# Kernel optimization log

Hardware: AMD Instinct MI355X
Metric: run time of the kernel (lower is better)

Reference implementation:

```python
"""Two-layer hybrid decoder trunk with meta tokens (interleaved + parallel mixers).

Inputs: x (BATCH, SEQ, D_MODEL) float32, positions (BATCH, SEQ) int32, learned meta tokens
(N_META, D_MODEL) and per-layer parameters (stacked over even / odd / all layers).
Output: (BATCH, SEQ, D_MODEL).

Even layers: pre-RMSNorm -> one combined input projection -> [mLSTM matrix-memory heads (chunkwise,
stabilised) || causal conv + RG-LRU channel groups (gated, Griffin style)] -> concat -> one output
projection -> residual. Odd layers: pre-RMSNorm -> one combined input projection -> [multi-head latent
attention (low-rank q / kv, decoupled rotary key, QK-norm) || forgetting attention (cumulative log-forget
bias, QK-norm, no rotary)] -> concat -> one output projection -> residual. Every layer is followed by a
pre-RMSNorm squared-ReLU MLP. 16 meta tokens are prepended and dropped at the end.
"""
import jax, jax.numpy as jnp
from jax import lax

D_MODEL = 1024
BATCH = 8
SEQ = 4096
DEPTH = 2

N_META = 16
EPS = 1e-6
D_FF = 4 * D_MODEL
A_HEADS = 4
A_DQK = D_MODEL // 8
A_DV = D_MODEL // 4
A_CHUNK = 64
B_WIDTH = D_MODEL
B_BLOCKS = 8
B_BLOCK = B_WIDTH // B_BLOCKS
CONV_W = 4
LRU_C = 8.0
C_HEADS = 8
C_Q_LORA = 3 * D_MODEL // 8
C_KV_LORA = D_MODEL // 4
C_NOPE = 64
C_ROPE = 32
C_V = 64
ROPE_THETA = 10000.0
D_HEADS = 8
D_HD = 64
ATT_BLOCK = 128

N_EVEN = (DEPTH + 1) // 2
N_ODD = DEPTH // 2
EVEN_SIZES = (A_HEADS * A_DQK, A_HEADS * A_DQK, A_HEADS * A_DV, A_HEADS * A_DV, A_HEADS, A_HEADS, B_WIDTH, B_WIDTH)
ODD_SIZES = (C_Q_LORA, C_KV_LORA, C_ROPE, D_HEADS * D_HD, D_HEADS * D_HD, D_HEADS * D_HD, D_HEADS)
P_EVEN = sum(EVEN_SIZES)
P_ODD = sum(ODD_SIZES)


def rmsnorm(x, g):
    xf = x.astype(jnp.float32)
    y = xf * lax.rsqrt(jnp.mean(xf * xf, axis=-1, keepdims=True) + EPS) * g.astype(jnp.float32)
    return y.astype(x.dtype)


def split_cols(z, sizes):
    out, start = [], 0
    for s in sizes:
        out.append(z[..., start:start + s])
        start += s
    return out


def pad_time(a, n, value=0.0):
    widths = [(0, 0), (0, 0), (n, 0)] + [(0, 0)] * (a.ndim - 3)
    return jnp.pad(a, widths, constant_values=value)


def to_heads(a, n_heads, d):
    b, t, _ = a.shape
    return a.reshape(b, t, n_heads, d).transpose(0, 2, 1, 3)


def from_heads(a):
    b, h, t, d = a.shape
    return a.transpose(0, 2, 1, 3).reshape(b, t, h * d)


def rope(x, pos):
    half = x.shape[-1] // 2
    freqs = ROPE_THETA ** (-jnp.arange(half, dtype=jnp.float32) / half)
    ang = pos[:, None, :, None].astype(jnp.float32) * freqs
    cos, sin = jnp.cos(ang), jnp.sin(ang)
    xf = x.astype(jnp.float32)
    x1, x2 = xf[..., :half], xf[..., half:]
    return jnp.concatenate([x1 * cos - x2 * sin, x1 * sin + x2 * cos], axis=-1).astype(x.dtype)


def mlstm_chunkwise(q, k, v, logi, logf):
    """Stabilised mLSTM in chunkwise-parallel form.
    q, k: (B, H, Tp, dqk) (k pre-scaled), v: (B, H, Tp, dv), logi / logf: (B, H, Tp) float32.
    Returns h (B, H, Tp, dv) float32 = (C_t q_t) / max(|n_t . q_t|, 1)."""
    bn, nh, tp, dqk = q.shape
    dv = v.shape[-1]
    nc = tp // A_CHUNK

    def chunks(a):
        a = a.astype(jnp.float32).reshape(bn, nh, nc, A_CHUNK, *a.shape[3:])
        return jnp.moveaxis(a, 2, 0)

    causal = jnp.tril(jnp.ones((A_CHUNK, A_CHUNK), dtype=bool))

    def step(carry, inp):
        c_state, n_state, m_state = carry
        qj, kj, vj, ij, fj = inp
        b = jnp.cumsum(fj, axis=-1)
        dmat = jnp.where(causal, b[..., :, None] - b[..., None, :] + ij[..., None, :], -jnp.inf)
        inter = b + m_state[..., None]
        m_row = jnp.maximum(inter, jnp.max(dmat, axis=-1))
        w_intra = jnp.exp(dmat - m_row[..., None])
        w_inter = jnp.exp(inter - m_row)
        s = jnp.einsum('bhtd,bhsd->bhts', qj, kj) * w_intra
        num = (w_inter[..., None] * jnp.einsum('bhtd,bhde->bhte', qj, c_state)
               + jnp.einsum('bhts,bhse->bhte', s, vj))
        den = w_inter * jnp.einsum('bhtd,bhd->bht', qj, n_state) + jnp.sum(s, axis=-1)
        h = num / jnp.maximum(jnp.abs(den), jnp.exp(-m_row))[..., None]
        g = b[..., -1]
        dk = g[..., None] - b + ij
        m_new = jnp.maximum(g + m_state, jnp.max(dk, axis=-1))
        wk = jnp.exp(dk - m_new[..., None])
        sc = jnp.exp(g + m_state - m_new)
        c_new = sc[..., None, None] * c_state + jnp.einsum('bhs,bhsd,bhse->bhde', wk, kj, vj)
        n_new = sc[..., None] * n_state + jnp.einsum('bhs,bhsd->bhd', wk, kj)
        return (c_new, n_new, m_new), h

    init = (jnp.zeros((bn, nh, dqk, dv), jnp.float32),
            jnp.zeros((bn, nh, dqk), jnp.float32),
            jnp.zeros((bn, nh), jnp.float32))
    _, hs = lax.scan(step, init, (chunks(q), chunks(k), chunks(v), chunks(logi), chunks(logf)))
    return jnp.moveaxis(hs, 0, 2).reshape(bn, nh, tp, dv)


def causal_depthwise_conv(x, w, b):
    k, c = w.shape
    y = lax.conv_general_dilated(x, w[:, None, :], window_strides=(1,), padding=[(k - 1, 0)],
                                 dimension_numbers=('NWC', 'WIO', 'NWC'), feature_group_count=c)
    return y + b


def rglru(x, w_a, b_a, w_x, b_x, lam):
    """Real-gated LRU: h_t = a_t h_{t-1} + sqrt(1 - a_t^2) (i_t x_t), a_t = sigmoid(lam)^(c r_t)."""
    bn, t, w = x.shape
    xb = x.reshape(bn, t, B_BLOCKS, B_BLOCK)
    r = jax.nn.sigmoid(jnp.einsum('btgi,gij->btgj', xb, w_a).reshape(bn, t, w) + b_a)
    i = jax.nn.sigmoid(jnp.einsum('btgi,gij->btgj', xb, w_x).reshape(bn, t, w) + b_x)
    log_a = -LRU_C * r.astype(jnp.float32) * jax.nn.softplus(-lam.astype(jnp.float32))
    a = jnp.exp(log_a)
    u = jnp.sqrt(-jnp.expm1(2.0 * log_a)) * (i * x).astype(jnp.float32)

    def combine(left, right):
        a1, u1 = left
        a2, u2 = right
        return a1 * a2, a2 * u1 + u2

    _, h = lax.associative_scan(combine, (a, u), axis=1)
    return h.astype(x.dtype)


def blocked_causal_attention(q, k, v, scale, n_pad, fcum=None):
    """Causal softmax attention swept over ATT_BLOCK-query blocks.
    q, k: (B, H, Tp, dk), v: (B, H, Tp, dv); the first n_pad positions are padding (masked as keys).
    fcum (B, H, Tp): cumulative log forget gates; adds fcum[t] - fcum[s] to logit[t, s]."""
    bn, nh, tp, _ = q.shape
    nb = tp // ATT_BLOCK
    kpos = jnp.arange(tp)
    kvalid = kpos >= n_pad

    def one_block(i):
        start = i * ATT_BLOCK
        qb = lax.dynamic_slice_in_dim(q, start, ATT_BLOCK, axis=2)
        qpos = start + jnp.arange(ATT_BLOCK)
        logits = jnp.einsum('bhqd,bhkd->bhqk', qb, k, preferred_element_type=jnp.float32) * scale
        if fcum is not None:
            fq = lax.dynamic_slice_in_dim(fcum, start, ATT_BLOCK, axis=2)
            logits = logits + (fq[..., :, None] - fcum[..., None, :])
        mask = (kpos[None, :] <= qpos[:, None]) & (kvalid[None, :] | (kpos[None, :] == qpos[:, None]))
        p = jax.nn.softmax(jnp.where(mask, logits, -jnp.inf), axis=-1)
        return jnp.einsum('bhqk,bhkd->bhqd', p.astype(v.dtype), v)

    out = lax.map(one_block, jnp.arange(nb))
    return jnp.moveaxis(out, 0, 2).reshape(bn, nh, tp, v.shape[-1])


def even_mixer(h, ln, w_in, b_if, a_norm_g, conv_w, conv_b, w_ra, b_ra, w_rx, b_rx, lam, w_out):
    bn, t, _ = h.shape
    z = rmsnorm(h, ln) @ w_in
    q, k, v, o, ig, fg, xb, gb = split_cols(z, EVEN_SIZES)
    q = to_heads(q, A_HEADS, A_DQK)
    k = to_heads(k, A_HEADS, A_DQK) * (A_DQK ** -0.5)
    v = to_heads(v, A_HEADS, A_DV)
    gates = (jnp.concatenate([ig, fg], axis=-1) + b_if).astype(jnp.float32)
    logi = gates[..., :A_HEADS].transpose(0, 2, 1)
    logf = jax.nn.log_sigmoid(gates[..., A_HEADS:]).transpose(0, 2, 1)
    pad = A_CHUNK - N_META
    ha = mlstm_chunkwise(pad_time(q, pad), pad_time(k, pad), pad_time(v, pad),
                         pad_time(logi, pad, -jnp.inf), pad_time(logf, pad))[:, :, pad:]
    ha = rmsnorm(ha.astype(h.dtype), a_norm_g) * jax.nn.sigmoid(to_heads(o, A_HEADS, A_DV))
    xc = causal_depthwise_conv(xb, conv_w, conv_b)
    hb = rglru(xc, w_ra, b_ra, w_rx, b_rx, lam) * jax.nn.gelu(gb)
    return jnp.concatenate([from_heads(ha), hb], axis=-1) @ w_out


def odd_mixer(h, pos_full, ln, w_in, b_f, g_qa, g_kva, w_uq, w_ukv, g_qn, g_qr, g_kn, g_kr,
              g_fq, g_fk, w_out):
    bn, t, _ = h.shape
    z = rmsnorm(h, ln) @ w_in
    cq, ckv, kr, fq, fk, fv, ff = split_cols(z, ODD_SIZES)
    pad = ATT_BLOCK - N_META
    q = to_heads(rmsnorm(cq, g_qa) @ w_uq, C_HEADS, C_NOPE + C_ROPE)
    kv = to_heads(rmsnorm(ckv, g_kva) @ w_ukv, C_HEADS, C_NOPE + C_V)
    q_nope = rmsnorm(q[..., :C_NOPE], g_qn)
    q_rope = rope(rmsnorm(q[..., C_NOPE:], g_qr), pos_full)
    k_nope = rmsnorm(kv[..., :C_NOPE], g_kn)
    k_rope = rope(rmsnorm(kr, g_kr)[:, None], pos_full)
    q_mla = jnp.concatenate([q_nope, q_rope], axis=-1)
    k_mla = jnp.concatenate([k_nope, jnp.broadcast_to(k_rope, (bn, C_HEADS, t, C_ROPE))], axis=-1)
    v_mla = kv[..., C_NOPE:]
    hc = blocked_causal_attention(pad_time(q_mla, pad), pad_time(k_mla, pad), pad_time(v_mla, pad),
                                  (C_NOPE + C_ROPE) ** -0.5, pad)[:, :, pad:]
    qf = rmsnorm(to_heads(fq, D_HEADS, D_HD), g_fq)
    kf = rmsnorm(to_heads(fk, D_HEADS, D_HD), g_fk)
    vf = to_heads(fv, D_HEADS, D_HD)
    logf = jax.nn.log_sigmoid((ff + b_f).astype(jnp.float32)).transpose(0, 2, 1)
    fcum = jnp.cumsum(pad_time(logf, pad), axis=-1)
    hd = blocked_causal_attention(pad_time(qf, pad), pad_time(kf, pad), pad_time(vf, pad),
                                  D_HD ** -0.5, pad, fcum)[:, :, pad:]
    return jnp.concatenate([from_heads(hc), from_heads(hd)], axis=-1) @ w_out


def sqrelu_mlp(h, ln, w1, w2):
    return jnp.square(jax.nn.relu(rmsnorm(h, ln) @ w1)) @ w2


def setup_inputs(seed: int = 0) -> dict:
    key = jax.random.key(seed)
    ks = iter(jax.random.split(key, 48))
    nrm = lambda shape, s: jax.random.normal(next(ks), shape, jnp.float32) * s
    gain = lambda shape: 1.0 + nrm(shape, 0.02)
    ne, no = N_EVEN, N_ODD
    x = jax.random.normal(next(ks), (BATCH, SEQ, D_MODEL), jnp.float32)
    positions = (jnp.arange(SEQ, dtype=jnp.int32)[None, :]
                 + jax.random.randint(next(ks), (BATCH, 1), 0, 1024, dtype=jnp.int32))
    meta = nrm((N_META, D_MODEL), 1.0)
    ev_ln = gain((ne, D_MODEL))
    ev_w_in = nrm((ne, D_MODEL, P_EVEN), D_MODEL ** -0.5)
    ev_b_if = jnp.concatenate([nrm((ne, A_HEADS), 0.1),
                               3.0 + 3.0 * jax.random.uniform(next(ks), (ne, A_HEADS))], axis=-1)
    ev_a_norm = gain((ne, A_DV))
    ev_conv_w = nrm((ne, CONV_W, B_WIDTH), CONV_W ** -0.5)
    ev_conv_b = nrm((ne, B_WIDTH), 0.01)
    ev_w_ra = nrm((ne, B_BLOCKS, B_BLOCK, B_BLOCK), B_BLOCK ** -0.5)
    ev_b_ra = nrm((ne, B_WIDTH), 0.01)
    ev_w_rx = nrm((ne, B_BLOCKS, B_BLOCK, B_BLOCK), B_BLOCK ** -0.5)
    ev_b_rx = nrm((ne, B_WIDTH), 0.01)
    a0 = jax.random.uniform(next(ks), (ne, B_WIDTH), jnp.float32, 0.9, 0.999)
    s0 = a0 ** (1.0 / LRU_C)
    ev_lam = jnp.log(s0) - jnp.log1p(-s0)
    ev_w_out = nrm((ne, A_HEADS * A_DV + B_WIDTH, D_MODEL), (A_HEADS * A_DV + B_WIDTH) ** -0.5)
    od_ln = gain((no, D_MODEL))
    od_w_in = nrm((no, D_MODEL, P_ODD), D_MODEL ** -0.5)
    od_b_f = 2.0 + nrm((no, D_HEADS), 0.5)
    od_g_qa = gain((no, C_Q_LORA))
    od_g_kva = gain((no, C_KV_LORA))
    od_w_uq = nrm((no, C_Q_LORA, C_HEADS * (C_NOPE + C_ROPE)), C_Q_LORA ** -0.5)
    od_w_ukv = nrm((no, C_KV_LORA, C_HEADS * (C_NOPE + C_V)), C_KV_LORA ** -0.5)
    od_g_qn = gain((no, C_NOPE))
    od_g_qr = gain((no, C_ROPE))
    od_g_kn = gain((no, C_NOPE))
    od_g_kr = gain((no, C_ROPE))
    od_g_fq = gain((no, D_HD))
    od_g_fk = gain((no, D_HD))
    od_w_out = nrm((no, C_HEADS * C_V + D_HEADS * D_HD, D_MODEL), (C_HEADS * C_V + D_HEADS * D_HD) ** -0.5)
    mlp_ln = gain((DEPTH, D_MODEL))
    w_ff1 = nrm((DEPTH, D_MODEL, D_FF), D_MODEL ** -0.5)
    w_ff2 = nrm((DEPTH, D_FF, D_MODEL), D_FF ** -0.5)
    return {"x": x, "positions": positions, "meta": meta,
            "ev_ln": ev_ln, "ev_w_in": ev_w_in, "ev_b_if": ev_b_if, "ev_a_norm": ev_a_norm,
            "ev_conv_w": ev_conv_w, "ev_conv_b": ev_conv_b, "ev_w_ra": ev_w_ra, "ev_b_ra": ev_b_ra,
            "ev_w_rx": ev_w_rx, "ev_b_rx": ev_b_rx, "ev_lam": ev_lam, "ev_w_out": ev_w_out,
            "od_ln": od_ln, "od_w_in": od_w_in, "od_b_f": od_b_f, "od_g_qa": od_g_qa,
            "od_g_kva": od_g_kva, "od_w_uq": od_w_uq, "od_w_ukv": od_w_ukv, "od_g_qn": od_g_qn,
            "od_g_qr": od_g_qr, "od_g_kn": od_g_kn, "od_g_kr": od_g_kr, "od_g_fq": od_g_fq,
            "od_g_fk": od_g_fk, "od_w_out": od_w_out,
            "mlp_ln": mlp_ln, "w_ff1": w_ff1, "w_ff2": w_ff2}


def reference(x, positions, meta,
              ev_ln, ev_w_in, ev_b_if, ev_a_norm, ev_conv_w, ev_conv_b, ev_w_ra, ev_b_ra,
              ev_w_rx, ev_b_rx, ev_lam, ev_w_out,
              od_ln, od_w_in, od_b_f, od_g_qa, od_g_kva, od_w_uq, od_w_ukv, od_g_qn, od_g_qr,
              od_g_kn, od_g_kr, od_g_fq, od_g_fk, od_w_out,
              mlp_ln, w_ff1, w_ff2):
    bn = x.shape[0]
    h = jnp.concatenate([jnp.broadcast_to(meta.astype(x.dtype), (bn, N_META, D_MODEL)), x], axis=1)
    meta_pos = jnp.broadcast_to(jnp.arange(N_META, dtype=jnp.int32)[None, :], (bn, N_META))
    pos_full = jnp.concatenate([meta_pos, positions + N_META], axis=1)
    for layer in range(DEPTH):
        if layer % 2 == 0:
            e = layer // 2
            h = h + even_mixer(h, ev_ln[e], ev_w_in[e], ev_b_if[e], ev_a_norm[e], ev_conv_w[e],
                               ev_conv_b[e], ev_w_ra[e], ev_b_ra[e], ev_w_rx[e], ev_b_rx[e],
                               ev_lam[e], ev_w_out[e])
        else:
            o = layer // 2
            h = h + odd_mixer(h, pos_full, od_ln[o], od_w_in[o], od_b_f[o], od_g_qa[o], od_g_kva[o],
                              od_w_uq[o], od_w_ukv[o], od_g_qn[o], od_g_qr[o], od_g_kn[o],
                              od_g_kr[o], od_g_fq[o], od_g_fk[o], od_w_out[o])
        h = h + sqrelu_mlp(h, mlp_ln[layer], w_ff1[layer], w_ff2[layer])
    return h[:, N_META:]
```

## Files before the change

kernel.hip:

```cpp
#include <hip/hip_runtime.h>
#include <hip/hip_cooperative_groups.h>
#include <cstdio>
#include <cstdint>
namespace cg = cooperative_groups;
namespace pg8 {
#define PG8_LAS __attribute__((address_space(3)))
typedef unsigned short bf16_t;
typedef short bf16x8 __attribute__((ext_vector_type(8)));
typedef float f32x4 __attribute__((ext_vector_type(4)));
typedef unsigned u32x4 __attribute__((ext_vector_type(4)));
constexpr int BM = 256, BK = 64, HALF = 128, HTB = HALF * BK * 2  , STAGE_BYTES = 8 * HTB, NXCD = 8, WGM = 8;

__host__ __device__ __forceinline__ int lds_byte(int r, int c) { const int st = (r >> 4) * 2 + (c >> 5), rr = r & 15, cc = c & 31, ob = rr * 64 + cc * 2; return st * 1024 + (ob ^ (((ob >> 9) & 1) << 5)); }
__host__ __device__ __forceinline__ void stage_rc(int b, int& R, int& C) { const int st = b / 1024, sb = b % 1024, swz = sb ^ (((sb >> 9) & 1) << 5); R = (st >> 1) * 16 + swz / 64; C = (st & 1) * 32 + (swz % 64) / 2; }
__host__ __device__ __forceinline__ int perm32(int rho) { const int n = rho >> 4, i = rho & 15; return 8 * (i >> 2) + 4 * n + (i & 3); }

struct Unit { int pm, pn; };
struct Gemm { const bf16_t* A; const bf16_t* Bt; int M, N, K, lda, ldb; };

struct StaticOrder {
    int nM, nN, nwg, G, c;
    __host__ __device__ void init(int M, int N, int G_, int c_) { nM = M / BM; nN = N / BM; nwg = nM * nN; G = G_; c = c_; }
    __host__ __device__ bool next(int i, Unit& u) const {
        const long L = (long)i * G + c; if (L >= nwg) return false;
        int wgid = (int)L; { const int q = nwg / NXCD, r = nwg % NXCD, xcd = wgid % NXCD, off = wgid / NXCD; wgid = (xcd < r ? xcd * (q + 1) : r * (q + 1) + (xcd - r) * q) + off; }
        const int nig = WGM * nN, gid = wgid / nig, fm = gid * WGM, gsz = (nM - fm) < WGM ? (nM - fm) : WGM;
        u.pm = fm + ((wgid % nig) % gsz); u.pn = (wgid % nig) / gsz; return true;
    }
    __device__ __forceinline__ void a_ready(const Unit&) const {}
    __device__ __forceinline__ void done(const Unit&) const {}
};
}
using pg8::bf16_t; using pg8::bf16x8; using pg8::f32x4;
#define DEVI __device__ __forceinline__

constexpr int T = 4112, NB = 8, M = NB * T, MP = 33024, NT = 512;
constexpr float EPS = 1e-6f;
constexpr float LOG2E = 1.4426950408889634f;

struct Params {
  const float *x; const int* pos; const float* meta;
  const float *ev_ln, *ev_w_in, *ev_b_if, *ev_a_norm, *ev_conv_w, *ev_conv_b, *ev_w_ra, *ev_b_ra, *ev_w_rx, *ev_b_rx, *ev_lam, *ev_w_out;
  const float *od_ln, *od_w_in, *od_b_f, *od_g_qa, *od_g_kva, *od_w_uq, *od_w_ukv, *od_g_qn, *od_g_qr, *od_g_kn, *od_g_kr, *od_g_fq, *od_g_fk, *od_w_out;
  const float *mlp_ln, *w_ff1, *w_ff2;
  float* out; unsigned char* ws;
};

constexpr size_t OFF_WINE  = 0;
constexpr size_t OFF_WOUTE = OFF_WINE + (size_t)5376 * 1024 * 2;
constexpr size_t OFF_FF1   = OFF_WOUTE + (size_t)1024 * 2048 * 2;
constexpr size_t OFF_FF2   = OFF_FF1 + (size_t)2 * 4096 * 1024 * 2;
constexpr size_t OFF_WINO  = OFF_FF2 + (size_t)2 * 4096 * 1024 * 2;
constexpr size_t OFF_WUQ   = OFF_WINO + (size_t)2304 * 1024 * 2;
constexpr size_t OFF_WUKV  = OFF_WUQ + (size_t)768 * 384 * 2;
constexpr size_t OFF_WOUTO = OFF_WUKV + (size_t)1024 * 256 * 2;
constexpr size_t OFF_WRA   = OFF_WOUTO + (size_t)1024 * 1024 * 2;
constexpr size_t OFF_WRX   = OFF_WRA + 262144;
constexpr size_t OFF_HMETA = OFF_WRX + 262144;
constexpr size_t OFF_GATES = OFF_HMETA + 524288;
constexpr size_t OFF_CTR   = OFF_GATES + (size_t)MP * 8 * 4;
constexpr size_t OFF_BAR   = OFF_CTR + 256;
constexpr size_t OFF_SS    = OFF_BAR + 14336;
constexpr size_t OFF_XN    = OFF_SS + (size_t)3 * MP * 4;
constexpr size_t OFF_Z     = OFF_XN + (size_t)MP * 1024 * 2;
constexpr int LDZE = 5120;
constexpr int LDZO = 2304;
constexpr size_t OFF_QRAW  = OFF_Z + (size_t)MP * LDZO * 2;
constexpr size_t OFF_KVRAW = OFF_QRAW + (size_t)MP * 768 * 2;
constexpr size_t OFF_KR    = OFF_KVRAW + (size_t)MP * 1024 * 2;
constexpr size_t OFF_ROPE  = OFF_KR + (size_t)MP * 32 * 2;
constexpr size_t OFF_FCUM  = OFF_ROPE + (size_t)MP * 32 * 4;
constexpr size_t OFF_YO    = OFF_FCUM + (size_t)64 * T * 4 + 256;
constexpr size_t OFF_SLAB  = (size_t)512 * 1024 * 1024 - (size_t)16 * 128 * 1024 * 4;

constexpr int HALF_LDS = 69632, SMEM_BYTES = 2 * HALF_LDS;

DEVI unsigned pk_bf16(float lo, float hi) { unsigned r; asm("v_cvt_pk_bf16_f32 %0, %1, %2" : "=v"(r) : "v"(lo), "v"(hi)); return r; }
DEVI float bf_lo(unsigned u) { return __uint_as_float(u << 16); }
DEVI float bf_hi(unsigned u) { return __uint_as_float(u & 0xffff0000u); }
DEVI float bf2f(bf16_t v) { return __uint_as_float(((unsigned)v) << 16); }
DEVI bf16_t f2bf(float f) { return (bf16_t)(pk_bf16(f, 0.f) & 0xffffu); }
DEVI int otid() { int t = threadIdx.x; asm volatile("" : "+v"(t)); return t; }
DEVI int obid() { int t = blockIdx.x; asm volatile("" : "+s"(t)); return t; }
DEVI float wave_sum(float v) { for (int o = 32; o; o >>= 1) v += __shfl_xor(v, o); return v; }
DEVI float sigmoidf_(float x) { return __builtin_amdgcn_rcpf(1.0f + __builtin_amdgcn_exp2f(-x * LOG2E)); }
DEVI float logsigmoidf_(float x) { return fminf(x, 0.f) - 0.6931471805599453f * __builtin_amdgcn_logf(1.0f + __builtin_amdgcn_exp2f(-fabsf(x) * LOG2E)); }
DEVI float neg_expm1_small(float x) { float q = 1.0f / 5040.0f; q = q * x + 1.0f / 720.0f; q = q * x + 1.0f / 120.0f; q = q * x + 1.0f / 24.0f; q = q * x + 1.0f / 6.0f; q = q * x + 0.5f; q = q * x + 1.0f; return -x * q; }
DEVI float* hrow(const Params& p, int r) {
  const int b = r / T, t = r - b * T;
  return t < 16 ? (float*)(p.ws + OFF_HMETA) + (size_t)(b * 16 + t) * 1024 : p.out + ((size_t)b * 4096 + (t - 16)) * 1024;
}
DEVI const float* xrow(const Params& p, int r) { const int b = r / T, t = r - b * T; return t < 16 ? p.meta + (size_t)t * 1024 : p.x + ((size_t)b * 4096 + (t - 16)) * 1024; }
DEVI bf16x8 mk8(uint2 a, uint2 b) { union { uint4 u; bf16x8 v; } c; c.u = make_uint4(a.x, a.y, b.x, b.y); return c.v; }
DEVI bf16x8 mk8u(uint4 a) { union { uint4 u; bf16x8 v; } c; c.u = a; return c.v; }
#define LBAR() do { asm volatile("s_waitcnt lgkmcnt(0)" ::: "memory"); __builtin_amdgcn_s_barrier(); asm volatile("" ::: "memory"); } while (0)
#define HBAR() do { asm volatile("s_waitcnt lgkmcnt(0)" ::: "memory"); hgen += 4u; \
    if (lane == 0) { (void)__hip_atomic_fetch_add(hcnt, 1u, __ATOMIC_RELAXED, __HIP_MEMORY_SCOPE_WORKGROUP); \
      while (__hip_atomic_load(hcnt, __ATOMIC_RELAXED, __HIP_MEMORY_SCOPE_WORKGROUP) < hgen) __builtin_amdgcn_s_sleep(1); } \
    asm volatile("" ::: "memory"); } while (0)
#define MFMA(a, b, c) __builtin_amdgcn_mfma_f32_16x16x32_bf16((a), (b), (c), 0, 0, 0)


namespace pg8 {
template <int ACT> struct EpiZ {
    static constexpr bool PERM = true, AFTER_DRAIN = false;
    bf16_t* O; int ldo; int gate0; float* gates; const float* ss;
    __device__ __forceinline__ void operator()(const f32x4 (&acc)[2][2][4][2], const Unit& u, int wr, int wc, int fr, int fq) const {
        const int row0 = u.pm * BM + wr * 64 + fr, col0 = u.pn * BM + wc * 32 + 8 * fq;
#pragma unroll
        for (int ai = 0; ai < 2; ++ai)
#pragma unroll
            for (int m = 0; m < 4; ++m) { const int row = row0 + ai * HALF + m * 16;
                const float rsc = ss ? rsqrtf(ss[row] * (1.0f / 1024.0f) + EPS) : 1.0f;
#pragma unroll
                for (int bj = 0; bj < 2; ++bj) { const int col = col0 + bj * HALF; f32x4 v0 = acc[ai][bj][m][0] * rsc, v1 = acc[ai][bj][m][1] * rsc;
                    if (ACT == 1) {
#pragma unroll
                        for (int j = 0; j < 4; ++j) { const float a = fmaxf(v0[j], 0.f), b = fmaxf(v1[j], 0.f); v0[j] = a * a; v1[j] = b * b; } }
                    if (col < gate0) { u32x4 w; w.x = pk_bf16(v0[0], v0[1]); w.y = pk_bf16(v0[2], v0[3]); w.z = pk_bf16(v1[0], v1[1]); w.w = pk_bf16(v1[2], v1[3]); *(u32x4*)(O + (size_t)row * ldo + col) = w; }
                    else if (col < gate0 + 8) { float* gp = gates + (size_t)row * 8; *(f32x4*)gp = v0; *(f32x4*)(gp + 4) = v1; } } }
    }
};
template <bool FIRST> struct EpiRes {
    static constexpr bool PERM = false, AFTER_DRAIN = false;
    const Params* p; float* ss; bf16_t* hb;
    __device__ __forceinline__ void operator()(const f32x4 (&acc)[2][2][4][2], const Unit& u, int wr, int wc, int fr, int fq) const {
        const int row0 = u.pm * BM + wr * 64 + fr, col0 = u.pn * BM + wc * 32 + 4 * fq;
#pragma unroll
        for (int ai = 0; ai < 2; ++ai)
#pragma unroll
            for (int m = 0; m < 4; ++m) { const int row = row0 + ai * HALF + m * 16;
                float sq = 0.f;
                if (row < M) { float* hp = hrow(*p, row) + col0; const float* sp = FIRST ? xrow(*p, row) + col0 : hp;
#pragma unroll
                    for (int bj = 0; bj < 2; ++bj)
#pragma unroll
                        for (int n = 0; n < 2; ++n) { f32x4 h = *(const f32x4*)(sp + bj * HALF + n * 16); h += acc[ai][bj][m][n]; *(f32x4*)(hp + bj * HALF + n * 16) = h;
                            if (ss) { sq += (h[0] * h[0] + h[1] * h[1]) + (h[2] * h[2] + h[3] * h[3]);
                                uint2 w; w.x = pk_bf16(h[0], h[1]); w.y = pk_bf16(h[2], h[3]); *(uint2*)(hb + (size_t)row * 1024 + col0 + bj * HALF + n * 16) = w; } } }
                if (ss) { sq += __shfl_xor(sq, 16); sq += __shfl_xor(sq, 32);
                    if (fq == 0 && row < M) (void)__hip_atomic_fetch_add(ss + row, sq, __ATOMIC_RELAXED, __HIP_MEMORY_SCOPE_AGENT); } }
    }
};

struct EpiSlab {
    static constexpr bool PERM = false, AFTER_DRAIN = false;
    float* slab; int ks;
    __device__ __forceinline__ void operator()(const f32x4 (&acc)[2][2][4][2], const Unit& u, int wr, int wc, int fr, int fq) const {
        const int col0 = u.pn * BM + wc * 32 + 4 * fq;
#pragma unroll
        for (int m = 0; m < 4; ++m) { float* sp = slab + ((size_t)(ks * 128 + wr * 64 + m * 16 + fr)) * 1024 + col0;
#pragma unroll
            for (int bj = 0; bj < 2; ++bj)
#pragma unroll
                for (int n = 0; n < 2; ++n) *(f32x4*)(sp + bj * HALF + n * 16) = acc[0][bj][m][n]; }
    }
};
struct TailOrder {
    int c, n, pm;
    __device__ __forceinline__ bool next(int i, Unit& u) const { if (i != 0 || c >= n) return false; u.pm = pm; u.pn = c & 3; return true; }
    __device__ __forceinline__ void a_ready(const Unit&) const {}
    __device__ __forceinline__ void done(const Unit&) const {}
};
template <class Epi, class Sched, bool ALIGN_EPI = false, bool SP2 = false>
__device__ __forceinline__ void gemm_phase(PG8_LAS unsigned char* lds, const Gemm g, const Sched& S, const Epi& E) {
    const int tid = otid(), wid = __builtin_amdgcn_readfirstlane(tid >> 6), lane = tid & 63, wr = wid >> 2, wc = wid & 3, fr = lane & 15, fq = lane >> 4;
    const int K = g.K, nt = K / BK;
    unsigned voffA[2], voffB[2];
#pragma unroll
    for (int i = 0; i < 2; ++i) { int R, C; stage_rc(tid * 16 + i * 8192, R, C); const int Rb = Epi::PERM ? ((R & ~31) + perm32(R & 31)) : R;
        voffA[i] = (unsigned)(R * g.lda + C) * 2u; voffB[i] = (unsigned)(Rb * g.ldb + C) * 2u; }
    const size_t kstep = (size_t)(BK * 2);
    const size_t hstepA = (size_t)HALF * g.lda * 2, hstepB = (size_t)HALF * g.ldb * 2;
    const size_t tstepA = 2 * hstepA, tstepB = 2 * hstepB;
    const unsigned ldsw = (unsigned)wid * 1024u;
    const int aoff = lds_byte(wr * 64 + fr, fq * 8), boff = lds_byte(wc * 32 + fr, fq * 8);
#define PG8_SA(b, h) (((b) * 2 + (h)) * HTB)
#define PG8_SB(b, h) ((4 + (b) * 2 + (h)) * HTB)
#define PG8_STAGE(bufoff, gbase, voff) do { _Pragma("unroll") for (int _i = 0; _i < 2; ++_i) \
        __builtin_amdgcn_global_load_lds((const unsigned*)((const char*)(gbase) + (voff)[_i]), (PG8_LAS unsigned*)(lds + (bufoff) + ldsw + _i * 8192), 16, 0, 0); } while (0)
#define PG8_LDA(dst, b, h) do { _Pragma("unroll") for (int m = 0; m < 4; ++m) _Pragma("unroll") for (int k = 0; k < 2; ++k) dst[m][k] = *(const PG8_LAS bf16x8*)(lds + PG8_SA(b, h) + aoff + m * 2048 + k * 1024); } while (0)
#define PG8_LDB(dst, b, h) do { _Pragma("unroll") for (int n = 0; n < 2; ++n) _Pragma("unroll") for (int k = 0; k < 2; ++k) dst[n][k] = *(const PG8_LAS bf16x8*)(lds + PG8_SB(b, h) + boff + n * 2048 + k * 1024); } while (0)
#define PG8_MMA(ai, bj, At, Bt) do { __builtin_amdgcn_s_setprio(1); _Pragma("unroll") for (int m = 0; m < 4; ++m) _Pragma("unroll") for (int n = 0; n < 2; ++n) _Pragma("unroll") for (int k = 0; k < 2; ++k) \
        acc[ai][bj][m][n] = __builtin_amdgcn_mfma_f32_16x16x32_bf16(Bt[n][k], At[m][k], acc[ai][bj][m][n], 0, 0, 0); __builtin_amdgcn_s_setprio(0); } while (0)
#define PG8_WAIT_V(n) asm volatile("s_waitcnt vmcnt(" #n ")" ::: "memory")
#define PG8_WAIT_L(n) asm volatile("s_waitcnt lgkmcnt(" #n ")" ::: "memory")
#define PG8_BAR __builtin_amdgcn_s_barrier()
#define PG8_SCHED __builtin_amdgcn_sched_barrier(0)
    Unit cur, nxt; int ui = 0;
    if (!S.next(0, cur)) return;
    f32x4 acc[2][2][4][2];
#pragma unroll
    for (int a = 0; a < 2; ++a)
#pragma unroll
        for (int b = 0; b < 2; ++b)
#pragma unroll
            for (int m = 0; m < 4; ++m)
#pragma unroll
                for (int n = 0; n < 2; ++n) acc[a][b][m][n] = (f32x4){0.f, 0.f, 0.f, 0.f};
    bf16x8 At[4][2], B0[2][2], B1[2][2];
    const char* cA = (const char*)g.A + (size_t)cur.pm * tstepA; const char* cB = (const char*)g.Bt + (size_t)cur.pn * tstepB;
    S.a_ready(cur);
    if constexpr (SP2) {
        PG8_STAGE(PG8_SB(0, 0), cB, voffB); PG8_STAGE(PG8_SB(0, 1), cB + hstepB, voffB); PG8_STAGE(PG8_SA(0, 0), cA, voffA); PG8_STAGE(PG8_SA(0, 1), cA + hstepA, voffA);
        if (wr == 1) PG8_BAR;
        PG8_WAIT_V(2); PG8_BAR;
        PG8_STAGE(PG8_SB(1, 0), cB + kstep, voffB); PG8_STAGE(PG8_SA(1, 0), cA + kstep, voffA); PG8_STAGE(PG8_SB(1, 1), cB + hstepB + kstep, voffB);
        PG8_WAIT_V(6); PG8_BAR;
    } else {
        PG8_STAGE(PG8_SB(0, 0), cB, voffB); PG8_STAGE(PG8_SA(0, 0), cA, voffA); PG8_STAGE(PG8_SB(0, 1), cB + hstepB, voffB); PG8_STAGE(PG8_SA(0, 1), cA + hstepA, voffA);
        if (wr == 1) PG8_BAR;
        PG8_WAIT_V(4); PG8_BAR;
        PG8_STAGE(PG8_SB(1, 0), cB + kstep, voffB); PG8_STAGE(PG8_SA(1, 0), cA + kstep, voffA); PG8_STAGE(PG8_SB(1, 1), cB + hstepB + kstep, voffB);
        PG8_WAIT_V(6); PG8_BAR;
    }
    for (;;) {
        const bool has_next = S.next(ui + 1, nxt);
        const char* nA = has_next ? (const char*)g.A + (size_t)nxt.pm * tstepA : cA; const char* nB = has_next ? (const char*)g.Bt + (size_t)nxt.pn * tstepB : cB;
        for (int t = 0; t < nt; t += 2) {
            const bool last = (t == nt - 2);
            const char* a1 = cA + (size_t)(t + 1) * kstep;
            const char* a2 = last ? nA : cA + (size_t)(t + 2) * kstep; const char* b2 = last ? nB : cB + (size_t)(t + 2) * kstep;
            const char* a3 = a2 + kstep; const char* b3 = b2 + kstep;
            if (last && has_next) S.a_ready(nxt);
            if constexpr (SP2) {
            PG8_LDB(B0, 0, 0); PG8_LDB(B1, 0, 1); PG8_SCHED; PG8_LDA(At, 0, 0); PG8_STAGE(PG8_SA(1, 1), a1 + hstepA, voffA);
            PG8_WAIT_V(8); PG8_WAIT_L(0); PG8_BAR; PG8_MMA(0, 0, At, B0); PG8_MMA(0, 1, At, B1); PG8_BAR; PG8_SCHED;
            PG8_LDA(At, 0, 1); PG8_STAGE(PG8_SB(0, 0), b2, voffB); PG8_STAGE(PG8_SB(0, 1), b2 + hstepB, voffB); PG8_STAGE(PG8_SA(0, 0), a2, voffA);
            PG8_WAIT_V(8); PG8_WAIT_L(0); PG8_BAR; PG8_MMA(1, 0, At, B0); PG8_MMA(1, 1, At, B1); PG8_BAR; PG8_SCHED;
            PG8_LDB(B0, 1, 0); PG8_LDB(B1, 1, 1); PG8_SCHED; PG8_LDA(At, 1, 0); PG8_STAGE(PG8_SA(0, 1), a2 + hstepA, voffA);
            PG8_WAIT_V(8); PG8_WAIT_L(0); PG8_BAR; PG8_MMA(0, 0, At, B0); PG8_MMA(0, 1, At, B1); PG8_BAR; PG8_SCHED;
            PG8_LDA(At, 1, 1); PG8_STAGE(PG8_SB(1, 0), b3, voffB); PG8_STAGE(PG8_SB(1, 1), b3 + hstepB, voffB); PG8_STAGE(PG8_SA(1, 0), a3, voffA);
            PG8_WAIT_V(8); PG8_WAIT_L(0); PG8_BAR; PG8_MMA(1, 0, At, B0); PG8_MMA(1, 1, At, B1); PG8_BAR; PG8_SCHED;
            } else {
            PG8_LDB(B0, 0, 0); PG8_SCHED; PG8_LDA(At, 0, 0); PG8_STAGE(PG8_SA(1, 1), a1 + hstepA, voffA);
            PG8_WAIT_L(8); PG8_BAR; PG8_WAIT_L(0); PG8_MMA(0, 0, At, B0); PG8_BAR; PG8_SCHED;
            PG8_LDB(B1, 0, 1); PG8_STAGE(PG8_SB(0, 0), b2, voffB);
            PG8_BAR; PG8_WAIT_L(0); PG8_MMA(0, 1, At, B1); PG8_BAR;
            PG8_LDA(At, 0, 1); PG8_STAGE(PG8_SA(0, 0), a2, voffA);
            PG8_BAR; PG8_WAIT_L(0); PG8_MMA(1, 0, At, B0); PG8_BAR; PG8_SCHED;
            PG8_STAGE(PG8_SB(0, 1), b2 + hstepB, voffB);
            PG8_WAIT_V(6); PG8_BAR; PG8_MMA(1, 1, At, B1); PG8_BAR;
            PG8_LDB(B0, 1, 0); PG8_SCHED; PG8_LDA(At, 1, 0); PG8_STAGE(PG8_SA(0, 1), a2 + hstepA, voffA);
            PG8_WAIT_L(8); PG8_BAR; PG8_WAIT_L(0); PG8_MMA(0, 0, At, B0); PG8_BAR; PG8_SCHED;
            PG8_LDB(B1, 1, 1); PG8_STAGE(PG8_SB(1, 0), b3, voffB);
            PG8_BAR; PG8_WAIT_L(0); PG8_MMA(0, 1, At, B1); PG8_BAR;
            PG8_LDA(At, 1, 1); PG8_STAGE(PG8_SA(1, 0), a3, voffA);
            PG8_BAR; PG8_WAIT_L(0); PG8_MMA(1, 0, At, B0); PG8_BAR; PG8_SCHED;
            PG8_STAGE(PG8_SB(1, 1), b3 + hstepB, voffB);
            PG8_WAIT_V(6); PG8_BAR; PG8_MMA(1, 1, At, B1); PG8_BAR;
            }
        }
        if constexpr (ALIGN_EPI) { if (wr == 0) PG8_BAR; }
        if constexpr (!Epi::AFTER_DRAIN) { E(acc, cur, wr, wc, fr, fq); S.done(cur); }
        if (!has_next) break;
#pragma unroll
        for (int a = 0; a < 2; ++a)
#pragma unroll
            for (int b = 0; b < 2; ++b)
#pragma unroll
                for (int m = 0; m < 4; ++m)
#pragma unroll
                    for (int n = 0; n < 2; ++n) acc[a][b][m][n] = (f32x4){0.f, 0.f, 0.f, 0.f};
        cur = nxt; cA = nA; cB = nB; ++ui;
        if constexpr (ALIGN_EPI) { if (wr == 1) PG8_BAR; }
    }
    PG8_WAIT_V(0);
    if constexpr (!ALIGN_EPI) { if (wr == 0) PG8_BAR; }
    PG8_BAR;
    if constexpr (Epi::AFTER_DRAIN) { E.fused(acc, cur, wr, wc, fr, fq, lds, wid, lane); S.done(cur); }
#undef PG8_SA
#undef PG8_SB
#undef PG8_STAGE
#undef PG8_LDA
#undef PG8_LDB
#undef PG8_MMA
#undef PG8_WAIT_V
#undef PG8_WAIT_L
#undef PG8_BAR
#undef PG8_SCHED
}
}
__device__ __forceinline__ void wconv(unsigned char* lds, const float* __restrict__ src, bf16_t* __restrict__ dst, int K, int Nsrc, int Ndst, int mode, int nbatch, const float* __restrict__ rg = nullptr) {
  float* tile = (float*)lds;
  const int tid = otid();
  const int tk = K >> 6, tn = Ndst >> 6, per = tk * tn, total = per * nbatch;
  for (int it = obid(); it < total; it += gridDim.x) {
    const int bi = it / per, rem = it - bi * per, kt = rem / tn, nt = rem - kt * tn;
    const float* s = src + (size_t)bi * K * Nsrc; bf16_t* d = dst + (size_t)bi * Ndst * K;
    const int nn = tid & 63, dcol = nt * 64 + nn;
    int scol; float scale = 1.f;
    if (mode == 0) scol = dcol < Nsrc ? dcol : -1;
    else {
      if (dcol < 2048) { scol = dcol; if (dcol >= 512 && dcol < 1024) scale = 0.08838834764831845f; }
      else if (dcol < 3072) scol = dcol - 2048 + 3080;
      else if (dcol < 4096) scol = dcol - 3072 + 2048;
      else if (dcol < 5120) scol = dcol - 4096 + 4104;
      else if (dcol < 5128) scol = dcol - 5120 + 3072;
      else scol = -1;
    }
    __syncthreads();
#pragma unroll
    for (int i = 0; i < 8; ++i) {
      const int kk = (tid >> 6) + 8 * i;
      float v = 0.f; if (scol >= 0) { v = s[(size_t)(kt * 64 + kk) * Nsrc + scol] * scale; if (rg) v *= rg[(size_t)bi * K + kt * 64 + kk]; }
      tile[kk * 65 + nn] = v;
    }
    __syncthreads();
    {
      const int q = tid, n2 = q >> 3, kc = q & 7;
      float v[8];
#pragma unroll
      for (int j = 0; j < 8; ++j) v[j] = tile[(kc * 8 + j) * 65 + n2];
      uint4 w = make_uint4(pk_bf16(v[0], v[1]), pk_bf16(v[2], v[3]), pk_bf16(v[4], v[5]), pk_bf16(v[6], v[7]));
      *(uint4*)(d + (size_t)(nt * 64 + n2) * K + kt * 64 + kc * 8) = w;
    }
  }
  __syncthreads();
}

__device__ __forceinline__ void norm_phase(const Params& p, const float* __restrict__ gain, int mode, int nslab) {
  const int tid = otid(); const int lane = tid & 63, wave = (obid() * NT + tid) >> 6, nw = gridDim.x * (NT / 64);
  bf16_t* xn = (bf16_t*)(p.ws + OFF_XN);
  auto srcrow = [&](int r) -> const float* {
    if (mode == 1 || (mode == 2 && r >= 32768)) return xrow(p, r);
    return hrow(p, r); };
  float4 v[4], vn[4];
  if (wave < M) { const float* src = srcrow(wave);
#pragma unroll
    for (int i = 0; i < 4; ++i) vn[i] = *(const float4*)(src + i * 256 + lane * 4); }
  for (int r = wave; r < M; r += nw) {
    float* hp = hrow(p, r);
#pragma unroll
    for (int i = 0; i < 4; ++i) v[i] = vn[i];
    if (r + nw < M) { const float* src = srcrow(r + nw);
#pragma unroll
      for (int i = 0; i < 4; ++i) vn[i] = *(const float4*)(src + i * 256 + lane * 4); }
    if (nslab > 0 && r >= 32768) {
      const float* sl = (const float*)(p.ws + OFF_SLAB) + (size_t)(r - 32768) * 1024 + lane * 4;
      for (int sI = 0; sI < nslab; ++sI)
#pragma unroll
        for (int i = 0; i < 4; ++i) { const float4 a = *(const float4*)(sl + (size_t)sI * 131072 + i * 256); v[i].x += a.x; v[i].y += a.y; v[i].z += a.z; v[i].w += a.w; }
#pragma unroll
      for (int i = 0; i < 4; ++i) *(float4*)(hp + i * 256 + lane * 4) = v[i];
    }
    float ss = 0.f;
#pragma unroll
    for (int i = 0; i < 4; ++i) ss += v[i].x * v[i].x + v[i].y * v[i].y + v[i].z * v[i].z + v[i].w * v[i].w;
    ss = wave_sum(ss);
    const float rs = rsqrtf(ss * (1.0f / 1024.0f) + EPS);
#pragma unroll
    for (int i = 0; i < 4; ++i) {
      const float4 g = *(const float4*)(gain + i * 256 + lane * 4);
      uint2 w; w.x = pk_bf16(v[i].x * rs * g.x, v[i].y * rs * g.y); w.y = pk_bf16(v[i].z * rs * g.z, v[i].w * rs * g.w);
      *(uint2*)(xn + (size_t)r * 1024 + i * 256 + lane * 4) = w;
    }
  }
}

__device__ __forceinline__ void mlstm_item(const Params& p, unsigned char* lds, int item, const int tid, unsigned* hcnt, unsigned& hgen) {
  const int w = tid >> 6, lane = tid & 63, fr = lane & 15, fq = lane >> 4;
  const int sl = item & 7, hh = (item >> 3) & 3, b = item >> 5;
  bf16_t* Z = (bf16_t*)(p.ws + OFF_Z);
  const float* GE = (const float*)(p.ws + OFF_GATES);
  bf16_t* Qs = (bf16_t*)lds;
  bf16_t* Ks = Qs + 64 * 136;
  bf16_t* Kt = Ks + 64 * 136;
  bf16_t* Vt = Kt + 128 * 72;
  bf16_t* Ct = Vt + 32 * 72;
  float* fv = (float*)(Ct + 32 * 136);
  float *rowt = fv, *cols = fv + 64, *winter = fv + 128, *emr = fv + 192, *wkv = fv + 256, *denv = fv + 320, *qn = fv + 384, *nv = fv + 448, *scal = fv + 576;
  const float bI = p.ev_b_if[hh], bF = p.ev_b_if[4 + hh];
  f32x4 Cacc[2][2];
#pragma unroll
  for (int i = 0; i < 2; ++i)
#pragma unroll
    for (int j = 0; j < 2; ++j) Cacc[i][j] = (f32x4){0.f, 0.f, 0.f, 0.f};
  float m_state = 0.f;
  HBAR();
  if (tid < 128) nv[tid] = 0.f;
  uint4 rqA[4], rkA[4], rvA, rqB[4], rkB[4], rvB; float giA = 0.f, gfA = 0.f, giB = 0.f, gfB = 0.f;
  auto prefetch = [&](int c, uint4 (&rq)[4], uint4 (&rk)[4], uint4& rv, float& gi, float& gf) {
#pragma unroll
    for (int i = 0; i < 4; ++i) {
      const int tok = 64 * c - 48 + lane;
      if (tok >= 0) { const bf16_t* s = Z + (size_t)(b * T + tok) * LDZE + hh * 128 + (4 * w + i) * 8; rq[i] = *(const uint4*)s; rk[i] = *(const uint4*)(s + 512); }
      else { rq[i] = make_uint4(0, 0, 0, 0); rk[i] = make_uint4(0, 0, 0, 0); }
    }
    { const int tok = 64 * c - 48 + lane;
      if (tok >= 0) rv = *(const uint4*)(Z + (size_t)(b * T + tok) * LDZE + 1024 + hh * 256 + sl * 32 + w * 8); else rv = make_uint4(0, 0, 0, 0); }
    if (w == 0) { const int tok = 64 * c - 48 + lane; if (tok >= 0) { gi = GE[(size_t)(b * T + tok) * 8 + hh]; gf = GE[(size_t)(b * T + tok) * 8 + 4 + hh]; } }
  };
  prefetch(0, rqA, rkA, rvA, giA, gfA); prefetch(1, rqB, rkB, rvB, giB, gfB);
  auto chunk_step = [&](const int c, uint4 (&rq)[4], uint4 (&rk)[4], uint4& rv, float& gi, float& gf) {
    if (w == 0) {
      const bool valid = (c > 0) || (lane >= 48);
      const float lf = valid ? logsigmoidf_(gf + bF) : 0.f;
      const float li = valid ? gi + bI : -INFINITY;
      float bb = lf;
#pragma unroll
      for (int o = 1; o < 64; o <<= 1) { const float t = __shfl_up(bb, o); if (lane >= o) bb += t; }
      const float g = __shfl(bb, 63);
      const float cs = li - bb;
      float pm = cs;
#pragma unroll
      for (int o = 1; o < 64; o <<= 1) { const float t = __shfl_up(pm, o); if (lane >= o) pm = fmaxf(pm, t); }
      const float pmax = __shfl(pm, 63);
      const float inter = bb + m_state, mrow = fmaxf(inter, bb + pm);
      rowt[lane] = bb - mrow; cols[lane] = cs; winter[lane] = __expf(inter - mrow); emr[lane] = __expf(-mrow);
      const float m_new = fmaxf(g + m_state, g + pmax);
      wkv[lane] = __expf(g + cs - m_new);
      if (lane == 0) scal[0] = __expf(g + m_state - m_new);
      m_state = m_new;
    }
#pragma unroll
    for (int i = 0; i < 4; ++i) { *(uint4*)(Qs + lane * 136 + (4 * w + i) * 8) = rq[i]; *(uint4*)(Ks + lane * 136 + (4 * w + i) * 8) = rk[i]; }
    { const unsigned vv[4] = {rv.x, rv.y, rv.z, rv.w};
#pragma unroll
      for (int j = 0; j < 4; ++j) { Vt[(w * 8 + 2 * j) * 72 + lane] = (bf16_t)(vv[j] & 0xffffu); Vt[(w * 8 + 2 * j + 1) * 72 + lane] = (bf16_t)(vv[j] >> 16); } }
#pragma unroll
    for (int dt = 0; dt < 2; ++dt)
#pragma unroll
      for (int et = 0; et < 2; ++et) { uint2 wv; wv.x = pk_bf16(Cacc[dt][et][0], Cacc[dt][et][1]); wv.y = pk_bf16(Cacc[dt][et][2], Cacc[dt][et][3]);
        *(uint2*)(Ct + (16 * et + fr) * 136 + 16 * (2 * w + dt) + 4 * fq) = wv; }
    HBAR();
#pragma unroll
    for (int i = 0; i < 4; ++i) {
      const float wks = wkv[lane];
      const unsigned kk[4] = {rk[i].x, rk[i].y, rk[i].z, rk[i].w};
#pragma unroll
      for (int j = 0; j < 4; ++j) { const unsigned pr = pk_bf16(bf_lo(kk[j]) * wks, bf_hi(kk[j]) * wks);
        Kt[((4 * w + i) * 8 + 2 * j) * 72 + lane] = (bf16_t)(pr & 0xffffu); Kt[((4 * w + i) * 8 + 2 * j + 1) * 72 + lane] = (bf16_t)(pr >> 16); }
    }
    if (c + 2 < 65) prefetch(c + 2, rq, rk, rv, gi, gf);
    f32x4 S[4];
#pragma unroll
    for (int st = 0; st < 4; ++st) S[st] = (f32x4){0.f, 0.f, 0.f, 0.f};
#pragma unroll
    for (int ks = 0; ks < 4; ++ks) {
      const bf16x8 bq = *(const bf16x8*)(Qs + (16 * w + fr) * 136 + 32 * ks + 8 * fq);
#pragma unroll
      for (int st = 0; st < 4; ++st) if (st <= w) { const bf16x8 ak = *(const bf16x8*)(Ks + (16 * st + fr) * 136 + 32 * ks + 8 * fq); S[st] = MFMA(ak, bq, S[st]); }
    }
    const float rt = rowt[16 * w + fr];
    float dsum = 0.f;
#pragma unroll
    for (int st = 0; st < 4; ++st)
#pragma unroll
      for (int r = 0; r < 4; ++r) {
        const int s = 16 * st + 4 * fq + r, t = 16 * w + fr;
        float v = 0.f; if (st <= w && s <= t) v = S[st][r] * __expf(rt + cols[s]);
        S[st][r] = v; dsum += v;
      }
    dsum += __shfl_xor(dsum, 16); dsum += __shfl_xor(dsum, 32);
    if (fq == 0) denv[16 * w + fr] = dsum;
    bf16x8 pa[2];
#pragma unroll
    for (int k2 = 0; k2 < 2; ++k2) { uint2 lo, hi; lo.x = pk_bf16(S[2 * k2][0], S[2 * k2][1]); lo.y = pk_bf16(S[2 * k2][2], S[2 * k2][3]);
      hi.x = pk_bf16(S[2 * k2 + 1][0], S[2 * k2 + 1][1]); hi.y = pk_bf16(S[2 * k2 + 1][2], S[2 * k2 + 1][3]); pa[k2] = mk8(lo, hi); }
    {
      const int t = tid >> 2, part = tid & 3; float s = 0.f;
#pragma unroll
      for (int j = 0; j < 4; ++j) { const uint4 qv = *(const uint4*)(Qs + t * 136 + part * 32 + j * 8); const float* np = nv + part * 32 + j * 8;
        s += bf_lo(qv.x) * np[0] + bf_hi(qv.x) * np[1] + bf_lo(qv.y) * np[2] + bf_hi(qv.y) * np[3] + bf_lo(qv.z) * np[4] + bf_hi(qv.z) * np[5] + bf_lo(qv.w) * np[6] + bf_hi(qv.w) * np[7]; }
      s += __shfl_xor(s, 1); s += __shfl_xor(s, 2);
      if (part == 0) qn[t] = s;
    }
    HBAR();
    f32x4 intra[2], inter[2];
#pragma unroll
    for (int et = 0; et < 2; ++et) { intra[et] = (f32x4){0.f, 0.f, 0.f, 0.f}; inter[et] = (f32x4){0.f, 0.f, 0.f, 0.f}; }
#pragma unroll
    for (int k2 = 0; k2 < 2; ++k2) if (2 * k2 <= w) {
#pragma unroll
      for (int et = 0; et < 2; ++et) {
        const uint2 v0 = *(const uint2*)(Vt + (16 * et + fr) * 72 + 32 * k2 + 4 * fq), v1 = *(const uint2*)(Vt + (16 * et + fr) * 72 + 32 * k2 + 16 + 4 * fq);
        intra[et] = MFMA(pa[k2], mk8(v0, v1), intra[et]);
      }
    }
#pragma unroll
    for (int kd = 0; kd < 4; ++kd) {
      const bf16x8 aq = *(const bf16x8*)(Qs + (16 * w + fr) * 136 + 32 * kd + 8 * fq);
#pragma unroll
      for (int et = 0; et < 2; ++et) { const bf16x8 cb = *(const bf16x8*)(Ct + (16 * et + fr) * 136 + 32 * kd + 8 * fq); inter[et] = MFMA(aq, cb, inter[et]); }
    }
#pragma unroll
    for (int r = 0; r < 4; ++r) {
      const int tl = 16 * w + 4 * fq + r, tok = 64 * c - 48 + tl;
      const float wi = winter[tl], dn = wi * qn[tl] + denv[tl], dd = fmaxf(fabsf(dn), emr[tl]), inv = 1.0f / dd;
      if (tok >= 0) {
#pragma unroll
        for (int et = 0; et < 2; ++et) Z[(size_t)(b * T + tok) * LDZE + 1024 + hh * 256 + sl * 32 + 16 * et + fr] = f2bf((wi * inter[et][r] + intra[et][r]) * inv);
      }
    }
    const float sc = scal[0];
#pragma unroll
    for (int dt = 0; dt < 2; ++dt)
#pragma unroll
      for (int et = 0; et < 2; ++et) {
        f32x4 a = Cacc[dt][et] * sc;
#pragma unroll
        for (int ks = 0; ks < 2; ++ks) { const bf16x8 ak = *(const bf16x8*)(Kt + (16 * (2 * w + dt) + fr) * 72 + 32 * ks + 8 * fq); const bf16x8 vb = *(const bf16x8*)(Vt + (16 * et + fr) * 72 + 32 * ks + 8 * fq); a = MFMA(ak, vb, a); }
        Cacc[dt][et] = a;
      }
    if (tid < 128) { float s = 0.f;
#pragma unroll
      for (int j = 0; j < 8; ++j) { const uint4 kv = *(const uint4*)(Kt + tid * 72 + j * 8); s += bf_lo(kv.x) + bf_hi(kv.x) + bf_lo(kv.y) + bf_hi(kv.y) + bf_lo(kv.z) + bf_hi(kv.z) + bf_lo(kv.w) + bf_hi(kv.w); }
      nv[tid] = sc * nv[tid] + s; }
    HBAR();
  };
  for (int c = 0; c < 65; c += 2) {
    chunk_step(c, rqA, rkA, rvA, giA, gfA);
    if (c + 1 < 65) chunk_step(c + 1, rqB, rkB, rvB, giB, gfB);
  }
}

__device__ __forceinline__ void rglru_item(const Params& p, unsigned char* lds, int item, const int tid, unsigned* hcnt, unsigned& hgen) {
  const int w = tid >> 6, lane = tid & 63, fr = lane & 15, fq = lane >> 4;
  const int q4 = item & 3, g = (item >> 2) & 7, b = item >> 5;
  bf16_t* Z = (bf16_t*)(p.ws + OFF_Z);
  bf16_t* raw = (bf16_t*)lds;
  bf16_t* xcA = raw + 67 * 136;
  float* xcF = (float*)(xcA + 64 * 136);
  float* aS = xcF + 2112;
  float* uS = aS + 2112;
  float* cw = uS + 2112;
  float* segP = cw + 640;
  float* segL = segP + 256;
  float* hst = segL + 256;
  HBAR();
  for (int i = tid; i < 640; i += 256) { const int k = i >> 7, c = i & 127; cw[i] = k < 4 ? p.ev_conv_w[k * 1024 + g * 128 + c] : p.ev_conv_b[g * 128 + c]; }
  if (tid < 204) ((unsigned*)raw)[tid] = 0u;
  if (tid < 64) hst[tid] = 0.f;
  const bf16_t* WA = (const bf16_t*)(p.ws + OFF_WRA) + (size_t)g * 16384;
  const bf16_t* WX = (const bf16_t*)(p.ws + OFF_WRX) + (size_t)g * 16384;
  bf16x8 wa[2][4], wx[2][4]; float ba[2], bx[2], sp[2];
#pragma unroll
  for (int nt = 0; nt < 2; ++nt) {
    const int jc = q4 * 32 + 16 * nt + fr, cgi = g * 128 + jc;
#pragma unroll
    for (int kk = 0; kk < 4; ++kk) { wa[nt][kk] = *(const bf16x8*)(WA + jc * 128 + 32 * kk + 8 * fq); wx[nt][kk] = *(const bf16x8*)(WX + jc * 128 + 32 * kk + 8 * fq); }
    ba[nt] = p.ev_b_ra[cgi]; bx[nt] = p.ev_b_rx[cgi]; sp[nt] = log1pf(__expf(-p.ev_lam[cgi]));
  }
  const int prow = tid >> 4, pch = tid & 15;
  uint4 rx[4];
  auto prefetch = [&](int ti) {
#pragma unroll
    for (int i = 0; i < 4; ++i) { const int t = 64 * ti + prow + 16 * i;
      if (t < T) rx[i] = *(const uint4*)(Z + (size_t)(b * T + t) * LDZE + 2048 + g * 128 + pch * 8); else rx[i] = make_uint4(0, 0, 0, 0); }
  };
  prefetch(0);
  int cur = 0;
  for (int ti = 0; ti < 65; ++ti) {
    HBAR();
#pragma unroll
    for (int i = 0; i < 4; ++i) *(uint4*)(raw + (3 + prow + 16 * i) * 136 + pch * 8) = rx[i];
    HBAR();
    {
      const int tr = tid >> 2, cp = tid & 3;
#pragma unroll
      for (int c8 = 0; c8 < 4; ++c8) {
        const int c0 = cp * 32 + c8 * 8; float o[8];
#pragma unroll
        for (int j = 0; j < 8; ++j) o[j] = cw[512 + c0 + j];
#pragma unroll
        for (int k = 0; k < 4; ++k) { const uint4 xv = *(const uint4*)(raw + (tr + k) * 136 + c0); const float* wp = cw + k * 128 + c0;
          o[0] += wp[0] * bf_lo(xv.x); o[1] += wp[1] * bf_hi(xv.x); o[2] += wp[2] * bf_lo(xv.y); o[3] += wp[3] * bf_hi(xv.y);
          o[4] += wp[4] * bf_lo(xv.z); o[5] += wp[5] * bf_hi(xv.z); o[6] += wp[6] * bf_lo(xv.w); o[7] += wp[7] * bf_hi(xv.w); }
        *(uint4*)(xcA + tr * 136 + c0) = make_uint4(pk_bf16(o[0], o[1]), pk_bf16(o[2], o[3]), pk_bf16(o[4], o[5]), pk_bf16(o[6], o[7]));
        if (cp == q4) {
#pragma unroll
          for (int j = 0; j < 8; ++j) xcF[tr * 33 + c8 * 8 + j] = o[j]; }
      }
    }
    HBAR();
    if (tid < 192) ((unsigned*)raw)[(tid >> 6) * 68 + (tid & 63)] = ((unsigned*)raw)[(64 + (tid >> 6)) * 68 + (tid & 63)];
    if (ti + 1 < 65) prefetch(ti + 1);
    bf16_t gbv[8];
    { const int j = tid & 31, seg = tid >> 5;
#pragma unroll
      for (int k = 0; k < 8; ++k) { const int t = 64 * ti + 8 * seg + k; gbv[k] = t < T ? Z[(size_t)(b * T + t) * LDZE + 4096 + g * 128 + q4 * 32 + j] : (bf16_t)0; } }
    {
      f32x4 R[2], I[2];
#pragma unroll
      for (int nt = 0; nt < 2; ++nt) { R[nt] = (f32x4){0.f, 0.f, 0.f, 0.f}; I[nt] = (f32x4){0.f, 0.f, 0.f, 0.f}; }
#pragma unroll
      for (int kk = 0; kk < 4; ++kk) { const bf16x8 ax = *(const bf16x8*)(xcA + (16 * w + fr) * 136 + 32 * kk + 8 * fq);
#pragma unroll
        for (int nt = 0; nt < 2; ++nt) { R[nt] = MFMA(ax, wa[nt][kk], R[nt]); I[nt] = MFMA(ax, wx[nt][kk], I[nt]); } }
#pragma unroll
      for (int nt = 0; nt < 2; ++nt)
#pragma unroll
        for (int r = 0; r < 4; ++r) {
          const int t = 16 * w + 4 * fq + r, jl = 16 * nt + fr;
          const float rg = sigmoidf_(R[nt][r] + ba[nt]), ig = sigmoidf_(I[nt][r] + bx[nt]);
          const float la = -8.0f * rg * sp[nt];
          aS[t * 33 + jl] = __builtin_amdgcn_exp2f(la * LOG2E);
          const float x2 = 2.0f * la, om = x2 > -0.25f ? neg_expm1_small(x2) : 1.0f - __builtin_amdgcn_exp2f(x2 * LOG2E);
          uS[t * 33 + jl] = __builtin_amdgcn_sqrtf(om) * (ig * xcF[t * 33 + jl]);
        }
    }
    HBAR();
    const int j = tid & 31, seg = tid >> 5;
    float Lk[8], Pk[8];
    { float P = 1.f, L = 0.f;
#pragma unroll
      for (int k = 0; k < 8; ++k) { const float a = aS[(8 * seg + k) * 33 + j], u = uS[(8 * seg + k) * 33 + j]; L = a * L + u; P = a * P; Lk[k] = L; Pk[k] = P; }
      segP[seg * 32 + j] = P; segL[seg * 32 + j] = L; }
    HBAR();
    { float hin = hst[cur * 32 + j];
#pragma unroll
      for (int s = 0; s < 7; ++s) if (s < seg) hin = segP[s * 32 + j] * hin + segL[s * 32 + j];
#pragma unroll
      for (int k = 0; k < 8; ++k) {
        const float hv = Lk[k] + Pk[k] * hin; const int t = 64 * ti + 8 * seg + k;
        if (k == 7 && seg == 7) hst[(cur ^ 1) * 32 + j] = hv;
        if (t < T) { bf16_t* gp = Z + (size_t)(b * T + t) * LDZE + 4096 + g * 128 + q4 * 32 + j; const float x = bf2f(gbv[k]);
          const float ge = x * sigmoidf_(1.5957691216057308f * (x + 0.044715f * x * x * x)); *gp = f2bf(hv * ge); }
      }
    }
    cur ^= 1;
  }
}

__device__ __forceinline__ void anorm_phase(const Params& p) {
  const int tid = otid(); const int lane = tid & 63, wave = (obid() * NT + tid) >> 6, nw = gridDim.x * (NT / 64);
  bf16_t* Z = (bf16_t*)(p.ws + OFF_Z);
  for (int r = wave; r < M; r += nw) {
    bf16_t* zr = Z + (size_t)r * LDZE;
    const uint4 h0 = *(const uint4*)(zr + 1024 + 16 * lane), h1 = *(const uint4*)(zr + 1024 + 16 * lane + 8);
    const uint4 o0 = *(const uint4*)(zr + 3072 + 16 * lane), o1 = *(const uint4*)(zr + 3072 + 16 * lane + 8);
    const unsigned hu[8] = {h0.x, h0.y, h0.z, h0.w, h1.x, h1.y, h1.z, h1.w}, ou[8] = {o0.x, o0.y, o0.z, o0.w, o1.x, o1.y, o1.z, o1.w};
    float hv[16], ov[16]; float ss = 0.f;
#pragma unroll
    for (int i = 0; i < 8; ++i) { hv[2 * i] = bf_lo(hu[i]); hv[2 * i + 1] = bf_hi(hu[i]); ov[2 * i] = bf_lo(ou[i]); ov[2 * i + 1] = bf_hi(ou[i]); ss += hv[2 * i] * hv[2 * i] + hv[2 * i + 1] * hv[2 * i + 1]; }
    ss += __shfl_xor(ss, 1); ss += __shfl_xor(ss, 2); ss += __shfl_xor(ss, 4); ss += __shfl_xor(ss, 8);
    const float rs = rsqrtf(ss * (1.0f / 256.0f) + EPS);
    const float* gp = p.ev_a_norm + ((16 * lane) & 255);
    unsigned res[8];
#pragma unroll
    for (int i = 0; i < 8; ++i) res[i] = pk_bf16(hv[2 * i] * rs * gp[2 * i] * sigmoidf_(ov[2 * i]), hv[2 * i + 1] * rs * gp[2 * i + 1] * sigmoidf_(ov[2 * i + 1]));
    *(uint4*)(zr + 3072 + 16 * lane) = make_uint4(res[0], res[1], res[2], res[3]);
    *(uint4*)(zr + 3072 + 16 * lane + 8) = make_uint4(res[4], res[5], res[6], res[7]);
  }
}

__device__ __forceinline__ void oddprep_phase(const Params& p) {
  const int tid = otid(); const int lane = tid & 63, wave = (obid() * NT + tid) >> 6, nw = gridDim.x * (NT / 64);
  bf16_t* Zo = (bf16_t*)(p.ws + OFF_Z);
  float* G = (float*)(p.ws + OFF_GATES);
  bf16_t* KR = (bf16_t*)(p.ws + OFF_KR);
  float* ROPE = (float*)(p.ws + OFF_ROPE);
  for (int r = wave; r < M; r += nw) {
    bf16_t* zr = Zo + (size_t)r * LDZO;
    {
      unsigned u[3]; float ss = 0.f;
#pragma unroll
      for (int j = 0; j < 3; ++j) { u[j] = *(const unsigned*)(zr + 128 * j + 2 * lane); ss += bf_lo(u[j]) * bf_lo(u[j]) + bf_hi(u[j]) * bf_hi(u[j]); }
      ss = wave_sum(ss); const float rs = rsqrtf(ss * (1.0f / 384.0f) + EPS);
#pragma unroll
      for (int j = 0; j < 3; ++j) { const float* gp = p.od_g_qa + 128 * j + 2 * lane; *(unsigned*)(zr + 128 * j + 2 * lane) = pk_bf16(bf_lo(u[j]) * rs * gp[0], bf_hi(u[j]) * rs * gp[1]); }
    }
    {
      const uint2 u = *(const uint2*)(zr + 384 + 4 * lane);
      float v0 = bf_lo(u.x), v1 = bf_hi(u.x), v2 = bf_lo(u.y), v3 = bf_hi(u.y);
      float ss = wave_sum(v0 * v0 + v1 * v1 + v2 * v2 + v3 * v3); const float rs = rsqrtf(ss * (1.0f / 256.0f) + EPS);
      const float* gp = p.od_g_kva + 4 * lane; uint2 o; o.x = pk_bf16(v0 * rs * gp[0], v1 * rs * gp[1]); o.y = pk_bf16(v2 * rs * gp[2], v3 * rs * gp[3]);
      *(uint2*)(zr + 384 + 4 * lane) = o;
    }
    {
      const int b = r / T, t = r - b * T;
      const int pos = t < 16 ? t : p.pos[b * 4096 + (t - 16)] + 16;
      const int i = lane & 15;
      const float freq = exp2f(-(float)i * 0.8304820237218406f);
      const float ang = (float)pos * freq;
      double rev = (double)ang * 0.15915494309189535; rev -= rint(rev);
      const float rf = (float)rev;
      const float cs = __builtin_amdgcn_cosf(rf), sn = __builtin_amdgcn_sinf(rf);
      float v = lane < 32 ? bf2f(zr[640 + lane]) : 0.f;
      const float ss = wave_sum(v * v); const float rs = rsqrtf(ss * (1.0f / 32.0f) + EPS);
      const float kn = lane < 32 ? v * rs * p.od_g_kr[lane & 31] : 0.f;
      const float pt = __shfl_xor(kn, 16);
      const float o = lane < 16 ? kn * cs - pt * sn : pt * sn + kn * cs;
      if (lane < 32) KR[(size_t)r * 32 + lane] = f2bf(o);
      if (lane < 16) { ROPE[(size_t)r * 32 + lane] = cs; ROPE[(size_t)r * 32 + 16 + lane] = sn; }
    }
#pragma unroll
    for (int which = 0; which < 2; ++which) {
      bf16_t* base = zr + (which ? 1184 : 672) + 8 * lane; const float* gg = (which ? p.od_g_fk : p.od_g_fq) + 8 * (lane & 7);
      const uint4 u = *(const uint4*)base; const unsigned uu[4] = {u.x, u.y, u.z, u.w};
      float v[8]; float ss = 0.f;
#pragma unroll
      for (int j = 0; j < 4; ++j) { v[2 * j] = bf_lo(uu[j]); v[2 * j + 1] = bf_hi(uu[j]); ss += v[2 * j] * v[2 * j] + v[2 * j + 1] * v[2 * j + 1]; }
      ss += __shfl_xor(ss, 1); ss += __shfl_xor(ss, 2); ss += __shfl_xor(ss, 4);
      const float rs = rsqrtf(ss * (1.0f / 64.0f) + EPS);
      *(uint4*)base = make_uint4(pk_bf16(v[0] * rs * gg[0], v[1] * rs * gg[1]), pk_bf16(v[2] * rs * gg[2], v[3] * rs * gg[3]), pk_bf16(v[4] * rs * gg[4], v[5] * rs * gg[5]), pk_bf16(v[6] * rs * gg[6], v[7] * rs * gg[7]));
    }
    if (lane < 8) { float* gp = G + (size_t)r * 8 + lane; *gp = logsigmoidf_(*gp + p.od_b_f[lane]); }
  }
}

__device__ __forceinline__ void fcum_item(const Params& p, unsigned char* lds, int item) {
  const int tid = otid(), b = item >> 3, hh = item & 7;
  const float* G = (const float*)(p.ws + OFF_GATES);
  float* FC = (float*)(p.ws + OFF_FCUM) + (size_t)item * T;
  float* part = (float*)lds;
  float loc[9]; float s = 0.f;
#pragma unroll
  for (int k = 0; k < 9; ++k) { const int t = tid * 9 + k; loc[k] = t < T ? G[(size_t)(b * T + t) * 8 + hh] : 0.f; s += loc[k]; }
  __syncthreads();
  part[tid] = s;
  __syncthreads();
  float pre = 0.f;
  for (int i = 0; i < tid; ++i) pre += part[i];
#pragma unroll
  for (int k = 0; k < 9; ++k) { const int t = tid * 9 + k; pre += loc[k]; if (t < T) FC[t] = pre; }
  __syncthreads();
}

__device__ __forceinline__ void headprep_phase(const Params& p) {
  bf16_t* QR = (bf16_t*)(p.ws + OFF_QRAW); bf16_t* KV = (bf16_t*)(p.ws + OFF_KVRAW);
  const float* ROPE = (const float*)(p.ws + OFF_ROPE);
  const int gt = obid() * NT + otid(), nth = gridDim.x * NT;
  for (int idx = gt; idx < M * 8; idx += nth) {
    const int r = idx >> 3, hh = idx & 7;
    { bf16_t* qp = QR + (size_t)r * 768 + hh * 96;
      float v[96]; float s1 = 0.f, s2 = 0.f;
#pragma unroll
      for (int c = 0; c < 12; ++c) { const uint4 u = *(const uint4*)(qp + 8 * c); const unsigned uu[4] = {u.x, u.y, u.z, u.w};
#pragma unroll
        for (int j = 0; j < 4; ++j) { v[8 * c + 2 * j] = bf_lo(uu[j]); v[8 * c + 2 * j + 1] = bf_hi(uu[j]); } }
#pragma unroll
      for (int i = 0; i < 64; ++i) s1 += v[i] * v[i];
#pragma unroll
      for (int i = 64; i < 96; ++i) s2 += v[i] * v[i];
      const float r1 = rsqrtf(s1 * (1.0f / 64.0f) + EPS), r2 = rsqrtf(s2 * (1.0f / 32.0f) + EPS);
#pragma unroll
      for (int i = 0; i < 64; ++i) v[i] = v[i] * r1 * p.od_g_qn[i];
#pragma unroll
      for (int i = 0; i < 32; ++i) v[64 + i] = v[64 + i] * r2 * p.od_g_qr[i];
#pragma unroll
      for (int i = 0; i < 16; ++i) { const float cs = ROPE[(size_t)r * 32 + i], sn = ROPE[(size_t)r * 32 + 16 + i]; const float x1 = v[64 + i], x2 = v[80 + i]; v[64 + i] = x1 * cs - x2 * sn; v[80 + i] = x1 * sn + x2 * cs; }
#pragma unroll
      for (int c = 0; c < 12; ++c) *(uint4*)(qp + 8 * c) = make_uint4(pk_bf16(v[8 * c], v[8 * c + 1]), pk_bf16(v[8 * c + 2], v[8 * c + 3]), pk_bf16(v[8 * c + 4], v[8 * c + 5]), pk_bf16(v[8 * c + 6], v[8 * c + 7]));
    }
    { bf16_t* kp = KV + (size_t)r * 1024 + hh * 128;
      float v[64]; float s1 = 0.f;
#pragma unroll
      for (int c = 0; c < 8; ++c) { const uint4 u = *(const uint4*)(kp + 8 * c); const unsigned uu[4] = {u.x, u.y, u.z, u.w};
#pragma unroll
        for (int j = 0; j < 4; ++j) { v[8 * c + 2 * j] = bf_lo(uu[j]); v[8 * c + 2 * j + 1] = bf_hi(uu[j]); } }
#pragma unroll
      for (int i = 0; i < 64; ++i) s1 += v[i] * v[i];
      const float r1 = rsqrtf(s1 * (1.0f / 64.0f) + EPS);
#pragma unroll
      for (int i = 0; i < 64; ++i) v[i] = v[i] * r1 * p.od_g_kn[i];
#pragma unroll
      for (int c = 0; c < 8; ++c) *(uint4*)(kp + 8 * c) = make_uint4(pk_bf16(v[8 * c], v[8 * c + 1]), pk_bf16(v[8 * c + 2], v[8 * c + 3]), pk_bf16(v[8 * c + 4], v[8 * c + 5]), pk_bf16(v[8 * c + 6], v[8 * c + 7]));
    }
  }
}

#define XB_TMO      128
#define XB_XCNT(j)  (256  + 64 * (j))
#define XB_XSUB(j)  (1280 + 64 * (j))
#define XB_XGEN(j)  (2304 + 64 * (j))
#define XB_TOP      3328
#define XB_TOPGEN   3392
#define XCD_BAR_WORDS 3456
#define XB_SPIN_CAP (1u << 18)
#define LAS __attribute__((address_space(3)))

__device__ __forceinline__ unsigned xb_ld(unsigned* p)              { return __hip_atomic_load(p, __ATOMIC_RELAXED, __HIP_MEMORY_SCOPE_AGENT); }
__device__ __forceinline__ unsigned xb_add(unsigned* p, unsigned v) { return __hip_atomic_fetch_add(p, v, __ATOMIC_RELAXED, __HIP_MEMORY_SCOPE_AGENT); }
__device__ __forceinline__ unsigned xb_xcc_id() { return (unsigned)__builtin_amdgcn_s_getreg((3 << 11) | 20) & 0xFu; }
#define XB_SPIN(cond, bar) do { unsigned _sp = 0; while (cond) { __builtin_amdgcn_s_sleep(1); \
    if ((++_sp & 255u) == 0u) { if (xb_ld(&(bar)[XB_TMO])) break; if (_sp > XB_SPIN_CAP) { atomicAdd(&(bar)[XB_TMO], 1u); break; } } } } while (0)

struct XcdBarrier {
    unsigned* bar; unsigned x;
    volatile LAS unsigned* st;
};

__device__ __forceinline__ XcdBarrier xcd_barrier_post(unsigned* bar, volatile LAS unsigned* st) {
    XcdBarrier b; b.bar = bar; b.x = xb_xcc_id(); b.st = st;
    if (threadIdx.x == 0) (void)xb_add(&bar[XB_XCNT(b.x)], 1u);
    return b;
}
__device__ __forceinline__ void xcd_barrier_complete(unsigned* bar, unsigned x, unsigned& nloc, unsigned& nx) {
    const unsigned G = gridDim.x * gridDim.y * gridDim.z;
    unsigned sum, cnt, mine, sp = 0u;
    for (;;) {
        sum = 0u; cnt = 0u; mine = 0u;
#pragma unroll
        for (unsigned j = 0; j < 16; ++j) { const unsigned c = xb_ld(&bar[XB_XCNT(j)]); sum += c; cnt += (c > 0u) ? 1u : 0u; mine = (j == x) ? c : mine; }
        if (sum == G) break;
        __builtin_amdgcn_s_sleep(1);
        if ((++sp & 255u) == 0u) { if (xb_ld(&bar[XB_TMO])) break; if (sp > XB_SPIN_CAP) { atomicAdd(&bar[XB_TMO], 1u); break; } }
    }
    nloc = mine > 0u ? mine : 1u; nx = cnt > 0u ? cnt : 1u;
}

__device__ __forceinline__ void xcd_barrier(const XcdBarrier& b) {
    asm volatile("s_waitcnt vmcnt(0)" ::: "memory");
    __syncthreads();
    if (threadIdx.x == 0) {
        unsigned* bar = b.bar;
        __builtin_amdgcn_s_waitcnt(0);
        unsigned nloc = b.st[0], nx = b.st[1];
        if (nloc == 0u) { xcd_barrier_complete(bar, b.x, nloc, nx); b.st[0] = nloc; b.st[1] = nx; }
        const unsigned old = xb_add(&bar[XB_XSUB(b.x)], 1u);
        const unsigned gen = old / nloc;
        if (old + 1u == (gen + 1u) * nloc) {
            __builtin_amdgcn_fence(__ATOMIC_RELEASE, "agent");
            asm volatile("s_waitcnt vmcnt(0)" ::: "memory");
            const unsigned og = xb_add(&bar[XB_TOP], 1u);
            const unsigned tg = og / nx;
            if (og + 1u == (tg + 1u) * nx) xb_add(&bar[XB_TOPGEN], 1u);
            else XB_SPIN(xb_ld(&bar[XB_TOPGEN]) == tg, bar);
            __builtin_amdgcn_fence(__ATOMIC_ACQUIRE, "agent");
            xb_add(&bar[XB_XGEN(b.x)], 1u);
            asm volatile("s_waitcnt vmcnt(0)" ::: "memory");
        } else {
            XB_SPIN(xb_ld(&bar[XB_XGEN(b.x)]) == gen, bar);
            __builtin_amdgcn_fence(__ATOMIC_ACQUIRE, "agent");
            asm volatile("s_waitcnt vmcnt(0)" ::: "memory");
        }
    }
    __syncthreads();
}

template <int DK, bool BIAS>
__device__ __forceinline__ void attn_item(unsigned char* lds, const bf16_t* __restrict__ Qp, int ldq, const bf16_t* __restrict__ Kp, int ldk, const bf16_t* __restrict__ K2p, int ldk2,
                          const bf16_t* __restrict__ Vp, int ldv, const float* __restrict__ fc, bf16_t* __restrict__ Op, int b, int q0, int qend, int nkv, float scale) {
  constexpr int KS = DK / 32, KST = DK + 8, NCH = DK / 8, NPIECE = 64 * NCH;
  const int tid = otid(), w = tid >> 6, lane = tid & 63, fr = lane & 15, fq = lane >> 4;
  bf16_t* Ksm = (bf16_t*)lds;
  bf16_t* Vtm = Ksm + 2 * 64 * KST;
  float* fkm = (float*)(Vtm + 2 * 64 * 72);
  const int rowb = b * T;
  const bool wact = q0 + 32 * w < qend;
  bf16x8 qf[2][KS];
#pragma unroll
  for (int qi = 0; qi < 2; ++qi) {
    const int qg = q0 + 32 * w + 16 * qi + fr;
#pragma unroll
    for (int ks = 0; ks < KS; ++ks) { uint4 u = make_uint4(0, 0, 0, 0); if (qg < qend) u = *(const uint4*)(Qp + (size_t)(rowb + qg) * ldq + 32 * ks + 8 * fq); qf[qi][ks] = mk8u(u); }
  }
  f32x4 O[4][2];
#pragma unroll
  for (int et = 0; et < 4; ++et)
#pragma unroll
    for (int qi = 0; qi < 2; ++qi) O[et][qi] = (f32x4){0.f, 0.f, 0.f, 0.f};
  float mrun[2] = {-1e30f, -1e30f}, lrun[2] = {0.f, 0.f};
  uint4 rk0A, rk1A = make_uint4(0, 0, 0, 0), rvA, rk0B = make_uint4(0, 0, 0, 0), rk1B = make_uint4(0, 0, 0, 0), rvB = make_uint4(0, 0, 0, 0); float rfkA = 0.f, rfkB = 0.f;
  const int krow0 = tid / NCH, kch0 = tid - krow0 * NCH, krow1 = (tid + 512) / NCH, kch1 = (tid + 512) - krow1 * NCH;
  const int vrow = tid & 63, vch = tid >> 6;
  auto kload = [&](int kg, int chn) -> uint4 {
    uint4 u = make_uint4(0, 0, 0, 0);
    if (kg < T) { if (DK == 64 || chn < 8) u = *(const uint4*)(Kp + (size_t)(rowb + kg) * ldk + chn * 8); else u = *(const uint4*)(K2p + (size_t)(rowb + kg) * ldk2 + (chn - 8) * 8); }
    return u; };
  auto prefetch = [&](int j, uint4& rk0, uint4& rk1, uint4& rv, float& rfk) {
    rk0 = kload(64 * j + krow0, kch0);
    if (NPIECE > 512 && tid + 512 < NPIECE) rk1 = kload(64 * j + krow1, kch1);
    { const int kg = 64 * j + vrow; rv = make_uint4(0, 0, 0, 0); if (kg < T) rv = *(const uint4*)(Vp + (size_t)(rowb + kg) * ldv + vch * 8); }
    if (BIAS && tid < 64) { const int kg = 64 * j + tid; rfk = kg < T ? -fc[kg] * LOG2E : 0.f; }
  };
  auto stage = [&](int buf, const uint4& rk0, const uint4& rk1, const uint4& rv, const float& rfk) {
    *(uint4*)(Ksm + (buf * 64 + krow0) * KST + kch0 * 8) = rk0;
    if (NPIECE > 512 && tid + 512 < NPIECE) *(uint4*)(Ksm + (buf * 64 + krow1) * KST + kch1 * 8) = rk1;
    { const unsigned vv[4] = {rv.x, rv.y, rv.z, rv.w};
#pragma unroll
      for (int jj = 0; jj < 4; ++jj) { Vtm[(buf * 64 + vch * 8 + 2 * jj) * 72 + vrow] = (bf16_t)(vv[jj] & 0xffffu); Vtm[(buf * 64 + vch * 8 + 2 * jj + 1) * 72 + vrow] = (bf16_t)(vv[jj] >> 16); } }
    if (BIAS && tid < 64) fkm[buf * 64 + tid] = rfk;
  };
  __syncthreads();
  prefetch(0, rk0A, rk1A, rvA, rfkA); stage(0, rk0A, rk1A, rvA, rfkA);
  if (nkv > 1) prefetch(1, rk0B, rk1B, rvB, rfkB);
  __syncthreads();
  const float sc2 = scale * LOG2E;
  auto tile_step = [&](const int j, uint4& pk0, uint4& pk1, uint4& pv, float& pfk, const uint4& sk0, const uint4& sk1, const uint4& sv, const float& sfk) {
    const int buf = j & 1;
    if (j + 2 < nkv) prefetch(j + 2, pk0, pk1, pv, pfk);
    if (wact && 64 * j <= q0 + 32 * w + 31) {
      f32x4 S[4][2];
#pragma unroll
      for (int kt = 0; kt < 4; ++kt)
#pragma unroll
        for (int qi = 0; qi < 2; ++qi) S[kt][qi] = (f32x4){0.f, 0.f, 0.f, 0.f};
#pragma unroll
      for (int ks = 0; ks < KS; ++ks)
#pragma unroll
        for (int kt = 0; kt < 4; ++kt) { const bf16x8 ak = *(const bf16x8*)(Ksm + (buf * 64 + 16 * kt + fr) * KST + 32 * ks + 8 * fq);
#pragma unroll
          for (int qi = 0; qi < 2; ++qi) S[kt][qi] = MFMA(ak, qf[qi][ks], S[kt][qi]); }
      bf16x8 pf[2][2];
      if (64 * j + 63 > q0 + 32 * w) {
#pragma unroll
        for (int qi = 0; qi < 2; ++qi) { const int qg = q0 + 32 * w + 16 * qi + fr;
#pragma unroll
          for (int kt = 0; kt < 4; ++kt)
#pragma unroll
            for (int r = 0; r < 4; ++r) { const int kg = 64 * j + 16 * kt + 4 * fq + r; if (kg > qg) S[kt][qi][r] = -1e30f; } }
      }
#pragma unroll
      for (int qi = 0; qi < 2; ++qi) {
        float mx = -3e38f;
        if (BIAS) {
#pragma unroll
          for (int kt = 0; kt < 4; ++kt) { const f32x4 nf = *(const f32x4*)(fkm + buf * 64 + 16 * kt + 4 * fq);
#pragma unroll
            for (int r = 0; r < 4; ++r) { const float t = fmaf(S[kt][qi][r], sc2, nf[r]); S[kt][qi][r] = t; mx = fmaxf(mx, t); } }
        } else {
#pragma unroll
          for (int kt = 0; kt < 4; ++kt)
#pragma unroll
            for (int r = 0; r < 4; ++r) mx = fmaxf(mx, S[kt][qi][r]);
          mx *= sc2;
        }
        mx = fmaxf(mx, __shfl_xor(mx, 16)); mx = fmaxf(mx, __shfl_xor(mx, 32));
        const float mold = mrun[qi], mnew = fmaxf(mold, mx);
        mrun[qi] = mnew;
        float ps = 0.f;
#pragma unroll
        for (int kt = 0; kt < 4; ++kt)
#pragma unroll
          for (int r = 0; r < 4; ++r) { const float pv = BIAS ? __builtin_amdgcn_exp2f(S[kt][qi][r] - mnew) : __builtin_amdgcn_exp2f(fmaf(S[kt][qi][r], sc2, -mnew)); S[kt][qi][r] = pv; ps += pv; }
        {
          const float alpha = __builtin_amdgcn_exp2f(mold - mnew);
          lrun[qi] *= alpha;
#pragma unroll
          for (int et = 0; et < 4; ++et) O[et][qi] *= alpha;
        }
        lrun[qi] += ps;
#pragma unroll
        for (int k2 = 0; k2 < 2; ++k2) { uint2 lo, hi; lo.x = pk_bf16(S[2 * k2][qi][0], S[2 * k2][qi][1]); lo.y = pk_bf16(S[2 * k2][qi][2], S[2 * k2][qi][3]);
          hi.x = pk_bf16(S[2 * k2 + 1][qi][0], S[2 * k2 + 1][qi][1]); hi.y = pk_bf16(S[2 * k2 + 1][qi][2], S[2 * k2 + 1][qi][3]); pf[qi][k2] = mk8(lo, hi); }
      }
#pragma unroll
      for (int k2 = 0; k2 < 2; ++k2)
#pragma unroll
        for (int et = 0; et < 4; ++et) {
          const uint2 v0 = *(const uint2*)(Vtm + (buf * 64 + 16 * et + fr) * 72 + 32 * k2 + 4 * fq), v1 = *(const uint2*)(Vtm + (buf * 64 + 16 * et + fr) * 72 + 32 * k2 + 16 + 4 * fq);
          const bf16x8 va = mk8(v0, v1);
#pragma unroll
          for (int qi = 0; qi < 2; ++qi) O[et][qi] = MFMA(va, pf[qi][k2], O[et][qi]);
        }
    }
    if (j + 1 < nkv) stage(buf ^ 1, sk0, sk1, sv, sfk);
    LBAR();
  };
  for (int j = 0; j < nkv; j += 2) {
    tile_step(j, rk0A, rk1A, rvA, rfkA, rk0B, rk1B, rvB, rfkB);
    if (j + 1 < nkv) tile_step(j + 1, rk0B, rk1B, rvB, rfkB, rk0A, rk1A, rvA, rfkA);
  }
#pragma unroll
  for (int qi = 0; qi < 2; ++qi) {
    const int qg = q0 + 32 * w + 16 * qi + fr;
    float l = lrun[qi]; l += __shfl_xor(l, 16); l += __shfl_xor(l, 32);
    const float inv = 1.0f / l;
    if (qg < qend) {
#pragma unroll
      for (int et = 0; et < 4; ++et) { uint2 o; o.x = pk_bf16(O[et][qi][0] * inv, O[et][qi][1] * inv); o.y = pk_bf16(O[et][qi][2] * inv, O[et][qi][3] * inv);
        *(uint2*)(Op + (size_t)(rowb + qg) * 1024 + 16 * et + 4 * fq) = o; }
    }
  }
}

__device__ __forceinline__ void attn_phase(const Params& p, unsigned char* lds) {
  __shared__ int s_item;
  unsigned* ctr = (unsigned*)(p.ws + OFF_CTR);
  bf16_t* Zo = (bf16_t*)(p.ws + OFF_Z); bf16_t* QR = (bf16_t*)(p.ws + OFF_QRAW); bf16_t* KV = (bf16_t*)(p.ws + OFF_KVRAW);
  bf16_t* KR = (bf16_t*)(p.ws + OFF_KR); bf16_t* Y = (bf16_t*)(p.ws + OFF_YO);
  const float* FC = (const float*)(p.ws + OFF_FCUM);
  for (;;) {
    __syncthreads();
    if (otid() == 0) s_item = (int)atomicAdd(ctr, 1u);
    __syncthreads();
    const int it = s_item;
    if (it >= 17 * 128) break;
    const int k = 16 - it / 128, rem = it & 127, type = rem & 1, hh = (rem >> 1) & 7, b = rem >> 4;
    const int q0 = k ? 16 + 256 * (k - 1) : 0, qend = k ? q0 + 256 : 16, nkv = k ? 4 * k + 1 : 1;
    if (type == 0)
      attn_item<96, false>(lds, QR + hh * 96, 768, KV + hh * 128, 1024, KR, 32, KV + hh * 128 + 64, 1024, nullptr, Y + hh * 64, b, q0, qend, nkv, 0.10206207261596575f);
    else
      attn_item<64, true>(lds, Zo + 672 + hh * 64, LDZO, Zo + 1184 + hh * 64, LDZO, nullptr, 0, Zo + 1696 + hh * 64, LDZO, FC + (size_t)(b * 8 + hh) * T, Y + 512 + hh * 64, b, q0, qend, nkv, 0.125f);
  }
}

__device__ __forceinline__ void tail_norm(const Params& p, int nslab, bool first, float* __restrict__ ss, bf16_t* __restrict__ hb) {
  const int tid = otid(); const int lane = tid & 63, wave = (obid() * NT + tid) >> 6;
  if (wave < 128) {
    const int r = 32768 + wave; float* hp = hrow(p, r); const float* src = first ? xrow(p, r) : hp;
    float4 v[4];
#pragma unroll
    for (int i = 0; i < 4; ++i) v[i] = *(const float4*)(src + i * 256 + lane * 4);
    const float* sl = (const float*)(p.ws + OFF_SLAB) + (size_t)wave * 1024 + lane * 4;
    for (int sI = 0; sI < nslab; ++sI)
#pragma unroll
      for (int i = 0; i < 4; ++i) { const float4 a = *(const float4*)(sl + (size_t)sI * 131072 + i * 256); v[i].x += a.x; v[i].y += a.y; v[i].z += a.z; v[i].w += a.w; }
    float sq = 0.f;
#pragma unroll
    for (int i = 0; i < 4; ++i) { sq += v[i].x * v[i].x + v[i].y * v[i].y + v[i].z * v[i].z + v[i].w * v[i].w; *(float4*)(hp + i * 256 + lane * 4) = v[i];
      uint2 w; w.x = pk_bf16(v[i].x, v[i].y); w.y = pk_bf16(v[i].z, v[i].w); *(uint2*)(hb + (size_t)r * 1024 + i * 256 + lane * 4) = w; }
    sq = wave_sum(sq);
    if (lane == 0) ss[r] = sq;
  }
}

template <class Epi>
__device__ __forceinline__ void run_gemm(unsigned char* smem, const bf16_t* A, int lda, const bf16_t* Bt, int N, int K, const Epi& E) {
  pg8::Gemm g{A, Bt, MP, N, K, lda, K};
  pg8::StaticOrder S; S.init(MP, N, (int)gridDim.x, obid());
  pg8::gemm_phase<Epi, pg8::StaticOrder, true, true>((PG8_LAS unsigned char*)smem, g, S, E);
}

template <bool FIRST>
__device__ __forceinline__ void run_gemm_res(const Params& p, unsigned char* smem, const bf16_t* A, int lda, const bf16_t* Bt, int K, float* ss, bf16_t* hb) {
  { pg8::Gemm g{A, Bt, 32768, 1024, K, lda, K};
    pg8::StaticOrder S; S.init(32768, 1024, (int)gridDim.x, obid());
    pg8::gemm_phase<pg8::EpiRes<FIRST>, pg8::StaticOrder, true, true>((PG8_LAS unsigned char*)smem, g, S, pg8::EpiRes<FIRST>{&p, ss, hb}); }
  { const int c = obid(), ks = c >> 2;
    pg8::TailOrder TS{c, 4 * (K >> 8), 128};
    pg8::Gemm g{A + ks * 256, Bt + ks * 256, MP, 1024, 256, lda, K};
    pg8::gemm_phase<pg8::EpiSlab, pg8::TailOrder, true, true>((PG8_LAS unsigned char*)smem, g, TS, pg8::EpiSlab{(float*)(p.ws + OFF_SLAB), ks}); }
}

__global__ void __launch_bounds__(NT, 2) fwd_megakernel(Params p) {
  cg::grid_group grid = cg::this_grid();
  __shared__ __attribute__((aligned(16))) unsigned char smem[SMEM_BYTES];
  unsigned char* ws = p.ws;
  bf16_t* XN = (bf16_t*)(ws + OFF_XN); bf16_t* Z = (bf16_t*)(ws + OFF_Z); float* GATES = (float*)(ws + OFF_GATES);
  __shared__ uint4 xb_words;
  if (threadIdx.x == 0) xb_words = make_uint4(0u, 0u, 0u, 0u);
  unsigned* barw = (unsigned*)(ws + OFF_BAR);
  if (blockIdx.x == 0) { for (int i = threadIdx.x; i < XCD_BAR_WORDS; i += NT) barw[i] = 0u; if (threadIdx.x == 0) *(unsigned*)(ws + OFF_CTR) = 0u; }
  float* SS = (float*)(ws + OFF_SS);
  for (int i = blockIdx.x * NT + threadIdx.x; i < 3 * MP; i += gridDim.x * NT) SS[i] = 0.f;
  wconv(smem, p.ev_w_in, (bf16_t*)(ws + OFF_WINE), 1024, 5128, 5376, 1, 1);
  wconv(smem, p.ev_w_out, (bf16_t*)(ws + OFF_WOUTE), 2048, 1024, 1024, 0, 1);
  wconv(smem, p.w_ff1, (bf16_t*)(ws + OFF_FF1), 1024, 4096, 4096, 0, 2, p.mlp_ln);
  wconv(smem, p.w_ff2, (bf16_t*)(ws + OFF_FF2), 4096, 1024, 1024, 0, 2);
  wconv(smem, p.od_w_in, (bf16_t*)(ws + OFF_WINO), 1024, 2216, 2304, 0, 1, p.od_ln);
  wconv(smem, p.od_w_uq, (bf16_t*)(ws + OFF_WUQ), 384, 768, 768, 0, 1);
  wconv(smem, p.od_w_ukv, (bf16_t*)(ws + OFF_WUKV), 256, 1024, 1024, 0, 1);
  wconv(smem, p.od_w_out, (bf16_t*)(ws + OFF_WOUTO), 1024, 1024, 1024, 0, 1);
  wconv(smem, p.ev_w_ra, (bf16_t*)(ws + OFF_WRA), 128, 128, 128, 0, 8);
  wconv(smem, p.ev_w_rx, (bf16_t*)(ws + OFF_WRX), 128, 128, 128, 0, 8);
  norm_phase(p, p.ev_ln, 1, 0);
  grid.sync();
  (void)xcd_barrier_post(barw, (volatile LAS unsigned*)&xb_words);
#define GSYNC() do { XcdBarrier xb_; xb_.bar = (unsigned*)(p.ws + OFF_BAR); xb_.x = xb_xcc_id(); xb_.st = (volatile LAS unsigned*)&xb_words; xcd_barrier(xb_); } while (0)
  run_gemm(smem, XN, 1024, (const bf16_t*)(ws + OFF_WINE), 5376, 1024, pg8::EpiZ<0>{Z, LDZE, 5120, GATES, nullptr});
  GSYNC();
  {
    __shared__ unsigned hbar_cnt[2];
    const int tid = otid(), half = tid >> 8, lt = tid & 255;
    __syncthreads(); if (tid < 2) hbar_cnt[tid] = 0u; __syncthreads();
    unsigned hgen = 0u; unsigned* hcnt = &hbar_cnt[half];
    const int G = (int)gridDim.x;
    for (int pr = obid(); pr < 128; pr += G) mlstm_item(p, smem + half * HALF_LDS, 2 * pr + half, lt, hcnt, hgen);
    { const int b0 = obid();
      for (int pr = b0 >= 128 ? b0 : b0 + G * ((127 - b0) / G + 1); pr < 256; pr += G) rglru_item(p, smem + half * HALF_LDS, 2 * (pr - 128) + half, lt, hcnt, hgen); }
  }
  GSYNC();
  anorm_phase(p);
  GSYNC();
  run_gemm_res<true>(p, smem, Z + 3072, LDZE, (const bf16_t*)(ws + OFF_WOUTE), 2048, SS, XN);
  GSYNC();
  for (int layer = 0; layer < 2; ++layer) {
    if (layer == 1) {
      tail_norm(p, 16, false, SS + MP, XN);
      GSYNC();
      run_gemm(smem, XN, 1024, (const bf16_t*)(ws + OFF_WINO), 2304, 1024, pg8::EpiZ<0>{Z, LDZO, 2208, GATES, SS + MP});
      GSYNC();
      oddprep_phase(p);
      GSYNC();
      run_gemm(smem, Z, LDZO, (const bf16_t*)(ws + OFF_WUQ), 768, 384, pg8::EpiZ<0>{(bf16_t*)(ws + OFF_QRAW), 768, 1 << 30, nullptr, nullptr});
      run_gemm(smem, Z + 384, LDZO, (const bf16_t*)(ws + OFF_WUKV), 1024, 256, pg8::EpiZ<0>{(bf16_t*)(ws + OFF_KVRAW), 1024, 1 << 30, nullptr, nullptr});
      for (int it = obid(); it < 64; it += gridDim.x) fcum_item(p, smem, it);
      GSYNC();
      headprep_phase(p);
      GSYNC();
      attn_phase(p, smem);
      GSYNC();
      run_gemm_res<false>(p, smem, (const bf16_t*)(ws + OFF_YO), 1024, (const bf16_t*)(ws + OFF_WOUTO), 1024, SS + 2 * MP, XN);
      GSYNC();
    }
    tail_norm(p, layer ? 4 : 8, layer == 0, SS + (layer ? 2 * MP : 0), XN);
    GSYNC();
    run_gemm(smem, XN, 1024, (const bf16_t*)(ws + OFF_FF1) + (size_t)layer * 4096 * 1024, 4096, 1024, pg8::EpiZ<1>{Z, 4096, 1 << 30, nullptr, SS + (layer ? 2 * MP : 0)});
    GSYNC();
    run_gemm_res<false>(p, smem, Z, 4096, (const bf16_t*)(ws + OFF_FF2) + (size_t)layer * 4096 * 1024, 4096, layer ? nullptr : SS + MP, XN);
    GSYNC();
  }
  {
    const int tid = otid(), lane = tid & 63, wave = (obid() * NT + tid) >> 6;
    if (wave < 128) { const int r = 32768 + wave; float* hp = hrow(p, r);
      const float* sl = (const float*)(ws + OFF_SLAB) + (size_t)wave * 1024 + lane * 4;
#pragma unroll
      for (int i = 0; i < 4; ++i) { float4 v = *(const float4*)(hp + i * 256 + lane * 4);
        for (int sI = 0; sI < 16; ++sI) { const float4 a = *(const float4*)(sl + (size_t)sI * 131072 + i * 256); v.x += a.x; v.y += a.y; v.z += a.z; v.w += a.w; }
        *(float4*)(hp + i * 256 + lane * 4) = v; } }
  }
}

extern "C" void kernel_launch(void* const* d_in, const int* in_sizes, int n_in, void* d_out, int out_size,
                              void* d_ws, size_t ws_size, hipStream_t stream) {
  static int grid_blocks = 0;
  if (!grid_blocks) {
    int dev = 0, cus = 0, per_cu = 0;
    (void)hipGetDevice(&dev);
    (void)hipDeviceGetAttribute(&cus, hipDeviceAttributeMultiprocessorCount, dev);
    (void)hipOccupancyMaxActiveBlocksPerMultiprocessor(&per_cu, fwd_megakernel, NT, 0);
    if (per_cu > 1) per_cu = 1;
    if (per_cu < 1) per_cu = 1;
    grid_blocks = cus * per_cu;
  }
  Params p{};
  const float** fp = (const float**)&p;
  (void)fp;
  p.x = (const float*)d_in[0]; p.pos = (const int*)d_in[1]; p.meta = (const float*)d_in[2];
  p.ev_ln = (const float*)d_in[3]; p.ev_w_in = (const float*)d_in[4]; p.ev_b_if = (const float*)d_in[5]; p.ev_a_norm = (const float*)d_in[6];
  p.ev_conv_w = (const float*)d_in[7]; p.ev_conv_b = (const float*)d_in[8]; p.ev_w_ra = (const float*)d_in[9]; p.ev_b_ra = (const float*)d_in[10];
  p.ev_w_rx = (const float*)d_in[11]; p.ev_b_rx = (const float*)d_in[12]; p.ev_lam = (const float*)d_in[13]; p.ev_w_out = (const float*)d_in[14];
  p.od_ln = (const float*)d_in[15]; p.od_w_in = (const float*)d_in[16]; p.od_b_f = (const float*)d_in[17]; p.od_g_qa = (const float*)d_in[18];
  p.od_g_kva = (const float*)d_in[19]; p.od_w_uq = (const float*)d_in[20]; p.od_w_ukv = (const float*)d_in[21]; p.od_g_qn = (const float*)d_in[22];
  p.od_g_qr = (const float*)d_in[23]; p.od_g_kn = (const float*)d_in[24]; p.od_g_kr = (const float*)d_in[25]; p.od_g_fq = (const float*)d_in[26];
  p.od_g_fk = (const float*)d_in[27]; p.od_w_out = (const float*)d_in[28];
  p.mlp_ln = (const float*)d_in[29]; p.w_ff1 = (const float*)d_in[30]; p.w_ff2 = (const float*)d_in[31];
  p.out = (float*)d_out; p.ws = (unsigned char*)d_ws;
  void* args[] = {&p};
  hipError_t e = hipLaunchCooperativeKernel((void*)fwd_megakernel, dim3(grid_blocks), dim3(NT), args, 0, stream);
  if (e != hipSuccess) fprintf(stderr, "cooperative launch failed: %s (grid %d)\n", hipGetErrorString(e), grid_blocks);
}
```

Baseline: 3.766 ms.

## Revert fused RMSNorm epilogues and half-block scans to full-block mLSTM/RG-LRU items

Removes the sum-of-squares accumulation and bf16 copy from the residual GEMM epilogues, the per-row rsqrt scaling in the projection epilogue, and the folding of norm gains into weights. Separate norm_phase passes are restored in their place. The mLSTM and RG-LRU scans switch from two independent half-block items with custom half barriers to one item per full 512-thread block. The workspace layout is also compacted, with attention output reusing the XN buffer. This trades extra full-activation norm passes for simpler epilogues, lower register pressure and no atomics, and changes how recurrent work maps to blocks.

```diff
diff --git a/kernel.hip b/kernel.hip
--- a/kernel.hip
+++ b/kernel.hip
@@ -60,8 +60,7 @@
 constexpr size_t OFF_GATES = OFF_HMETA + 524288;
 constexpr size_t OFF_CTR   = OFF_GATES + (size_t)MP * 8 * 4;
 constexpr size_t OFF_BAR   = OFF_CTR + 256;
-constexpr size_t OFF_SS    = OFF_BAR + 14336;
-constexpr size_t OFF_XN    = OFF_SS + (size_t)3 * MP * 4;
+constexpr size_t OFF_XN    = OFF_BAR + 14336;
 constexpr size_t OFF_Z     = OFF_XN + (size_t)MP * 1024 * 2;
 constexpr int LDZE = 5120;
 constexpr int LDZO = 2304;
@@ -70,9 +69,8 @@
 constexpr size_t OFF_KR    = OFF_KVRAW + (size_t)MP * 1024 * 2;
 constexpr size_t OFF_ROPE  = OFF_KR + (size_t)MP * 32 * 2;
 constexpr size_t OFF_FCUM  = OFF_ROPE + (size_t)MP * 32 * 4;
-constexpr size_t OFF_YO    = OFF_FCUM + (size_t)64 * T * 4 + 256;
-constexpr size_t OFF_SLAB  = (size_t)512 * 1024 * 1024 - (size_t)16 * 128 * 1024 * 4;
-
+
+constexpr size_t OFF_SLAB  = OFF_Z + (size_t)MP * LDZE * 2;
 constexpr int HALF_LDS = 69632, SMEM_BYTES = 2 * HALF_LDS;
 
 DEVI unsigned pk_bf16(float lo, float hi) { unsigned r; asm("v_cvt_pk_bf16_f32 %0, %1, %2" : "=v"(r) : "v"(lo), "v"(hi)); return r; }
@@ -104,16 +102,15 @@
 namespace pg8 {
 template <int ACT> struct EpiZ {
     static constexpr bool PERM = true, AFTER_DRAIN = false;
-    bf16_t* O; int ldo; int gate0; float* gates; const float* ss;
+    bf16_t* O; int ldo; int gate0; float* gates;
     __device__ __forceinline__ void operator()(const f32x4 (&acc)[2][2][4][2], const Unit& u, int wr, int wc, int fr, int fq) const {
         const int row0 = u.pm * BM + wr * 64 + fr, col0 = u.pn * BM + wc * 32 + 8 * fq;
 #pragma unroll
         for (int ai = 0; ai < 2; ++ai)
 #pragma unroll
             for (int m = 0; m < 4; ++m) { const int row = row0 + ai * HALF + m * 16;
-                const float rsc = ss ? rsqrtf(ss[row] * (1.0f / 1024.0f) + EPS) : 1.0f;
-#pragma unroll
-                for (int bj = 0; bj < 2; ++bj) { const int col = col0 + bj * HALF; f32x4 v0 = acc[ai][bj][m][0] * rsc, v1 = acc[ai][bj][m][1] * rsc;
+#pragma unroll
+                for (int bj = 0; bj < 2; ++bj) { const int col = col0 + bj * HALF; f32x4 v0 = acc[ai][bj][m][0], v1 = acc[ai][bj][m][1];
                     if (ACT == 1) {
 #pragma unroll
                         for (int j = 0; j < 4; ++j) { const float a = fmaxf(v0[j], 0.f), b = fmaxf(v1[j], 0.f); v0[j] = a * a; v1[j] = b * b; } }
@@ -123,23 +120,18 @@
 };
 template <bool FIRST> struct EpiRes {
     static constexpr bool PERM = false, AFTER_DRAIN = false;
-    const Params* p; float* ss; bf16_t* hb;
+    const Params* p;
     __device__ __forceinline__ void operator()(const f32x4 (&acc)[2][2][4][2], const Unit& u, int wr, int wc, int fr, int fq) const {
         const int row0 = u.pm * BM + wr * 64 + fr, col0 = u.pn * BM + wc * 32 + 4 * fq;
 #pragma unroll
         for (int ai = 0; ai < 2; ++ai)
 #pragma unroll
             for (int m = 0; m < 4; ++m) { const int row = row0 + ai * HALF + m * 16;
-                float sq = 0.f;
                 if (row < M) { float* hp = hrow(*p, row) + col0; const float* sp = FIRST ? xrow(*p, row) + col0 : hp;
 #pragma unroll
                     for (int bj = 0; bj < 2; ++bj)
 #pragma unroll
-                        for (int n = 0; n < 2; ++n) { f32x4 h = *(const f32x4*)(sp + bj * HALF + n * 16); h += acc[ai][bj][m][n]; *(f32x4*)(hp + bj * HALF + n * 16) = h;
-                            if (ss) { sq += (h[0] * h[0] + h[1] * h[1]) + (h[2] * h[2] + h[3] * h[3]);
-                                uint2 w; w.x = pk_bf16(h[0], h[1]); w.y = pk_bf16(h[2], h[3]); *(uint2*)(hb + (size_t)row * 1024 + col0 + bj * HALF + n * 16) = w; } } }
-                if (ss) { sq += __shfl_xor(sq, 16); sq += __shfl_xor(sq, 32);
-                    if (fq == 0 && row < M) (void)__hip_atomic_fetch_add(ss + row, sq, __ATOMIC_RELAXED, __HIP_MEMORY_SCOPE_AGENT); } }
+                        for (int n = 0; n < 2; ++n) { f32x4 h = *(const f32x4*)(sp + bj * HALF + n * 16); h += acc[ai][bj][m][n]; *(f32x4*)(hp + bj * HALF + n * 16) = h; } } }
     }
 };
 
@@ -281,7 +273,7 @@
 #undef PG8_SCHED
 }
 }
-__device__ __forceinline__ void wconv(unsigned char* lds, const float* __restrict__ src, bf16_t* __restrict__ dst, int K, int Nsrc, int Ndst, int mode, int nbatch, const float* __restrict__ rg = nullptr) {
+__device__ __forceinline__ void wconv(unsigned char* lds, const float* __restrict__ src, bf16_t* __restrict__ dst, int K, int Nsrc, int Ndst, int mode, int nbatch) {
   float* tile = (float*)lds;
   const int tid = otid();
   const int tk = K >> 6, tn = Ndst >> 6, per = tk * tn, total = per * nbatch;
@@ -303,7 +295,7 @@
 #pragma unroll
     for (int i = 0; i < 8; ++i) {
       const int kk = (tid >> 6) + 8 * i;
-      float v = 0.f; if (scol >= 0) { v = s[(size_t)(kt * 64 + kk) * Nsrc + scol] * scale; if (rg) v *= rg[(size_t)bi * K + kt * 64 + kk]; }
+      float v = 0.f; if (scol >= 0) v = s[(size_t)(kt * 64 + kk) * Nsrc + scol] * scale;
       tile[kk * 65 + nn] = v;
     }
     __syncthreads();
@@ -512,6 +504,147 @@
   for (int c = 0; c < 65; c += 2) {
     chunk_step(c, rqA, rkA, rvA, giA, gfA);
     if (c + 1 < 65) chunk_step(c + 1, rqB, rkB, rvB, giB, gfB);
+  }
+}
+
+__device__ __forceinline__ void mlstm_item8(const Params& p, unsigned char* lds, int item) {
+  const int tid = otid(), w = __builtin_amdgcn_readfirstlane(tid >> 6), lane = tid & 63, fr = lane & 15, fq = lane >> 4;
+  const int s2 = item & 3, hh = (item >> 2) & 3, b = item >> 4;
+  bf16_t* Z = (bf16_t*)(p.ws + OFF_Z);
+  const float* GE = (const float*)(p.ws + OFF_GATES);
+  bf16_t* Qs = (bf16_t*)lds;
+  bf16_t* Ks = Qs + 64 * 136;
+  bf16_t* Kt = Ks + 64 * 136;
+  bf16_t* Vt = Kt + 128 * 72;
+  bf16_t* Ct = Vt + 64 * 72;
+  bf16_t* Sp = Ct + 64 * 136;
+  float* fv = (float*)(Sp + 64 * 72);
+  float *rowt = fv, *cols = fv + 64, *winter = fv + 128, *emr = fv + 192, *wkv = fv + 256, *qn = fv + 320, *nv = fv + 384, *scal = fv + 512, *dpart = fv + 576;
+  const float bI = p.ev_b_if[hh], bF = p.ev_b_if[4 + hh];
+  f32x4 Cacc[4];
+#pragma unroll
+  for (int j = 0; j < 4; ++j) Cacc[j] = (f32x4){0.f, 0.f, 0.f, 0.f};
+  float m_state = 0.f;
+  __syncthreads();
+  if (tid < 128) nv[tid] = 0.f;
+  uint4 rq[2], rk[2], rv; float gi = 0.f, gf = 0.f;
+  auto prefetch = [&](int c) {
+    const int tok = 64 * c - 48 + lane;
+    if (tok >= 0) { const bf16_t* sp = Z + (size_t)(b * T + tok) * LDZE + hh * 128 + (2 * w) * 8; rq[0] = *(const uint4*)sp; rq[1] = *(const uint4*)(sp + 8); rk[0] = *(const uint4*)(sp + 512); rk[1] = *(const uint4*)(sp + 520);
+      rv = *(const uint4*)(Z + (size_t)(b * T + tok) * LDZE + 1024 + hh * 256 + s2 * 64 + w * 8); }
+    else { rq[0] = rq[1] = rk[0] = rk[1] = rv = make_uint4(0, 0, 0, 0); }
+    if (w == 0 && tok >= 0) { gi = GE[(size_t)(b * T + tok) * 8 + hh]; gf = GE[(size_t)(b * T + tok) * 8 + 4 + hh]; }
+  };
+  prefetch(0);
+  for (int c = 0; c < 65; ++c) {
+    if (w == 0) {
+      const bool valid = (c > 0) || (lane >= 48);
+      const float lf = valid ? logsigmoidf_(gf + bF) : 0.f;
+      const float li = valid ? gi + bI : -INFINITY;
+      float bb = lf;
+#pragma unroll
+      for (int o = 1; o < 64; o <<= 1) { const float t = __shfl_up(bb, o); if (lane >= o) bb += t; }
+      const float g = __shfl(bb, 63);
+      const float cs = li - bb;
+      float pm = cs;
+#pragma unroll
+      for (int o = 1; o < 64; o <<= 1) { const float t = __shfl_up(pm, o); if (lane >= o) pm = fmaxf(pm, t); }
+      const float pmax = __shfl(pm, 63);
+      const float inter = bb + m_state, mrow = fmaxf(inter, bb + pm);
+      rowt[lane] = bb - mrow; cols[lane] = cs; winter[lane] = __expf(inter - mrow); emr[lane] = __expf(-mrow);
+      const float m_new = fmaxf(g + m_state, g + pmax);
+      wkv[lane] = __expf(g + cs - m_new);
+      if (lane == 0) scal[0] = __expf(g + m_state - m_new);
+      m_state = m_new;
+    }
+#pragma unroll
+    for (int i = 0; i < 2; ++i) { *(uint4*)(Qs + lane * 136 + (2 * w + i) * 8) = rq[i]; *(uint4*)(Ks + lane * 136 + (2 * w + i) * 8) = rk[i]; }
+    { const unsigned vv[4] = {rv.x, rv.y, rv.z, rv.w};
+#pragma unroll
+      for (int j = 0; j < 4; ++j) { Vt[(w * 8 + 2 * j) * 72 + lane] = (bf16_t)(vv[j] & 0xffffu); Vt[(w * 8 + 2 * j + 1) * 72 + lane] = (bf16_t)(vv[j] >> 16); } }
+#pragma unroll
+    for (int et = 0; et < 4; ++et) { uint2 wv; wv.x = pk_bf16(Cacc[et][0], Cacc[et][1]); wv.y = pk_bf16(Cacc[et][2], Cacc[et][3]);
+      *(uint2*)(Ct + (16 * et + fr) * 136 + 16 * w + 4 * fq) = wv; }
+    LBAR();
+    { const float wks = wkv[lane];
+#pragma unroll
+      for (int i = 0; i < 2; ++i) { const unsigned kk[4] = {rk[i].x, rk[i].y, rk[i].z, rk[i].w};
+#pragma unroll
+        for (int j = 0; j < 4; ++j) { const unsigned pr = pk_bf16(bf_lo(kk[j]) * wks, bf_hi(kk[j]) * wks);
+          Kt[((2 * w + i) * 8 + 2 * j) * 72 + lane] = (bf16_t)(pr & 0xffffu); Kt[((2 * w + i) * 8 + 2 * j + 1) * 72 + lane] = (bf16_t)(pr >> 16); } } }
+    if (c + 1 < 65) prefetch(c + 1);
+    auto stile = [&](const int st, const int tt) {
+      f32x4 S = (f32x4){0.f, 0.f, 0.f, 0.f};
+#pragma unroll
+      for (int ks = 0; ks < 4; ++ks) { const bf16x8 ak = *(const bf16x8*)(Ks + (16 * st + fr) * 136 + 32 * ks + 8 * fq); const bf16x8 bq = *(const bf16x8*)(Qs + (16 * tt + fr) * 136 + 32 * ks + 8 * fq); S = MFMA(ak, bq, S); }
+      const int t = 16 * tt + fr; const float rt = rowt[t]; float ds = 0.f;
+#pragma unroll
+      for (int r = 0; r < 4; ++r) { const int sI = 16 * st + 4 * fq + r; float v = 0.f; if (sI <= t) v = S[r] * __expf(rt + cols[sI]); S[r] = v; ds += v; }
+      ds += __shfl_xor(ds, 16); ds += __shfl_xor(ds, 32);
+      if (fq == 0) dpart[st * 64 + t] = ds;
+      uint2 wv; wv.x = pk_bf16(S[0], S[1]); wv.y = pk_bf16(S[2], S[3]);
+      *(uint2*)(Sp + t * 72 + 16 * st + 4 * fq) = wv;
+    };
+    if (w == 0) { stile(0, 0); stile(0, 3); }
+    else if (w == 1) { stile(0, 1); stile(1, 3); }
+    else if (w == 2) { stile(1, 1); stile(2, 3); }
+    else if (w == 3) { stile(0, 2); stile(3, 3); }
+    else if (w == 4) { stile(1, 2); }
+    else if (w == 5) { stile(2, 2); }
+    {
+      const int t = tid >> 3, part = tid & 7; float sacc = 0.f;
+#pragma unroll
+      for (int j = 0; j < 2; ++j) { const uint4 qv = *(const uint4*)(Qs + t * 136 + part * 16 + j * 8); const float* np = nv + part * 16 + j * 8;
+        sacc += bf_lo(qv.x) * np[0] + bf_hi(qv.x) * np[1] + bf_lo(qv.y) * np[2] + bf_hi(qv.y) * np[3] + bf_lo(qv.z) * np[4] + bf_hi(qv.z) * np[5] + bf_lo(qv.w) * np[6] + bf_hi(qv.w) * np[7]; }
+      sacc += __shfl_xor(sacc, 1); sacc += __shfl_xor(sacc, 2); sacc += __shfl_xor(sacc, 4);
+      if (part == 0) qn[t] = sacc;
+    }
+    LBAR();
+    { const int tt = w & 3, eh = w >> 2;
+      f32x4 intra[2], inter[2];
+#pragma unroll
+      for (int e2 = 0; e2 < 2; ++e2) { intra[e2] = (f32x4){0.f, 0.f, 0.f, 0.f}; inter[e2] = (f32x4){0.f, 0.f, 0.f, 0.f}; }
+#pragma unroll
+      for (int k2 = 0; k2 < 2; ++k2) if (2 * k2 <= tt) {
+        const uint2 a0 = *(const uint2*)(Sp + (16 * tt + fr) * 72 + 32 * k2 + 4 * fq);
+        uint2 a1 = make_uint2(0u, 0u); if (2 * k2 + 1 <= tt) a1 = *(const uint2*)(Sp + (16 * tt + fr) * 72 + 32 * k2 + 16 + 4 * fq);
+        const bf16x8 pa = mk8(a0, a1);
+#pragma unroll
+        for (int e2 = 0; e2 < 2; ++e2) { const int et = 2 * eh + e2;
+          const uint2 v0 = *(const uint2*)(Vt + (16 * et + fr) * 72 + 32 * k2 + 4 * fq), v1 = *(const uint2*)(Vt + (16 * et + fr) * 72 + 32 * k2 + 16 + 4 * fq);
+          intra[e2] = MFMA(pa, mk8(v0, v1), intra[e2]); }
+      }
+#pragma unroll
+      for (int kd = 0; kd < 4; ++kd) { const bf16x8 aq = *(const bf16x8*)(Qs + (16 * tt + fr) * 136 + 32 * kd + 8 * fq);
+#pragma unroll
+        for (int e2 = 0; e2 < 2; ++e2) { const bf16x8 cb = *(const bf16x8*)(Ct + (16 * (2 * eh + e2) + fr) * 136 + 32 * kd + 8 * fq); inter[e2] = MFMA(aq, cb, inter[e2]); } }
+#pragma unroll
+      for (int r = 0; r < 4; ++r) {
+        const int tl = 16 * tt + 4 * fq + r, tok = 64 * c - 48 + tl;
+        float dsum = 0.f;
+#pragma unroll
+        for (int st = 0; st < 4; ++st) if (st <= tt) dsum += dpart[st * 64 + tl];
+        const float wi = winter[tl], dn = wi * qn[tl] + dsum, dd = fmaxf(fabsf(dn), emr[tl]), inv = 1.0f / dd;
+        if (tok >= 0) {
+#pragma unroll
+          for (int e2 = 0; e2 < 2; ++e2) Z[(size_t)(b * T + tok) * LDZE + 1024 + hh * 256 + s2 * 64 + 16 * (2 * eh + e2) + fr] = f2bf((wi * inter[e2][r] + intra[e2][r]) * inv);
+        }
+      }
+    }
+    { const float sc = scal[0];
+#pragma unroll
+      for (int et = 0; et < 4; ++et) {
+        f32x4 a = Cacc[et] * sc;
+#pragma unroll
+        for (int ks = 0; ks < 2; ++ks) { const bf16x8 ak = *(const bf16x8*)(Kt + (16 * w + fr) * 72 + 32 * ks + 8 * fq); const bf16x8 vb = *(const bf16x8*)(Vt + (16 * et + fr) * 72 + 32 * ks + 8 * fq); a = MFMA(ak, vb, a); }
+        Cacc[et] = a;
+      }
+      if (tid >= 384) { const int d = tid - 384; float sacc = 0.f;
+#pragma unroll
+        for (int j = 0; j < 8; ++j) { const uint4 kv = *(const uint4*)(Kt + d * 72 + j * 8); sacc += bf_lo(kv.x) + bf_hi(kv.x) + bf_lo(kv.y) + bf_hi(kv.y) + bf_lo(kv.z) + bf_hi(kv.z) + bf_lo(kv.w) + bf_hi(kv.w); }
+        nv[d] = sc * nv[d] + sacc; }
+    }
+    LBAR();
   }
 }
 
@@ -616,6 +749,114 @@
         const float hv = Lk[k] + Pk[k] * hin; const int t = 64 * ti + 8 * seg + k;
         if (k == 7 && seg == 7) hst[(cur ^ 1) * 32 + j] = hv;
         if (t < T) { bf16_t* gp = Z + (size_t)(b * T + t) * LDZE + 4096 + g * 128 + q4 * 32 + j; const float x = bf2f(gbv[k]);
+          const float ge = x * sigmoidf_(1.5957691216057308f * (x + 0.044715f * x * x * x)); *gp = f2bf(hv * ge); }
+      }
+    }
+    cur ^= 1;
+  }
+}
+
+__device__ __forceinline__ void rglru_item8(const Params& p, unsigned char* lds, int item) {
+  const int tid = otid(), w = __builtin_amdgcn_readfirstlane(tid >> 6), lane = tid & 63, fr = lane & 15, fq = lane >> 4;
+  const int h2 = item & 1, g = (item >> 1) & 7, b = item >> 4;
+  bf16_t* Z = (bf16_t*)(p.ws + OFF_Z);
+  bf16_t* raw = (bf16_t*)lds;
+  bf16_t* xcA = raw + 67 * 136;
+  float* xcF = (float*)(xcA + 64 * 136);
+  float* aS = xcF + 64 * 65;
+  float* uS = aS + 64 * 65;
+  float* cw = uS + 64 * 65;
+  float* segP = cw + 640;
+  float* segL = segP + 512;
+  float* hst = segL + 512;
+  LBAR();
+  for (int i = tid; i < 640; i += NT) { const int k = i >> 7, c = i & 127; cw[i] = k < 4 ? p.ev_conv_w[k * 1024 + g * 128 + c] : p.ev_conv_b[g * 128 + c]; }
+  if (tid < 204) ((unsigned*)raw)[tid] = 0u;
+  if (tid < 128) hst[tid] = 0.f;
+  const int tt = w & 3, jh = w >> 2;
+  const bf16_t* WA = (const bf16_t*)(p.ws + OFF_WRA) + (size_t)g * 16384;
+  const bf16_t* WX = (const bf16_t*)(p.ws + OFF_WRX) + (size_t)g * 16384;
+  bf16x8 wa[2][4], wx[2][4]; float ba[2], bx[2], sp[2];
+#pragma unroll
+  for (int nt = 0; nt < 2; ++nt) {
+    const int jc = h2 * 64 + jh * 32 + 16 * nt + fr, cgi = g * 128 + jc;
+#pragma unroll
+    for (int kk = 0; kk < 4; ++kk) { wa[nt][kk] = *(const bf16x8*)(WA + jc * 128 + 32 * kk + 8 * fq); wx[nt][kk] = *(const bf16x8*)(WX + jc * 128 + 32 * kk + 8 * fq); }
+    ba[nt] = p.ev_b_ra[cgi]; bx[nt] = p.ev_b_rx[cgi]; sp[nt] = log1pf(__expf(-p.ev_lam[cgi]));
+  }
+  const int prow = tid >> 4, pch = tid & 15;
+  uint4 rx[2];
+  auto prefetch = [&](int ti) {
+#pragma unroll
+    for (int i = 0; i < 2; ++i) { const int t = 64 * ti + prow + 32 * i;
+      if (t < T) rx[i] = *(const uint4*)(Z + (size_t)(b * T + t) * LDZE + 2048 + g * 128 + pch * 8); else rx[i] = make_uint4(0, 0, 0, 0); }
+  };
+  prefetch(0);
+  int cur = 0;
+  for (int ti = 0; ti < 65; ++ti) {
+    LBAR();
+#pragma unroll
+    for (int i = 0; i < 2; ++i) *(uint4*)(raw + (3 + prow + 32 * i) * 136 + pch * 8) = rx[i];
+    LBAR();
+    {
+      const int tr = tid >> 3, cp = tid & 7;
+#pragma unroll
+      for (int c8 = 0; c8 < 2; ++c8) {
+        const int c0 = cp * 16 + c8 * 8; float o[8];
+#pragma unroll
+        for (int j = 0; j < 8; ++j) o[j] = cw[512 + c0 + j];
+#pragma unroll
+        for (int k = 0; k < 4; ++k) { const uint4 xv = *(const uint4*)(raw + (tr + k) * 136 + c0); const float* wp = cw + k * 128 + c0;
+          o[0] += wp[0] * bf_lo(xv.x); o[1] += wp[1] * bf_hi(xv.x); o[2] += wp[2] * bf_lo(xv.y); o[3] += wp[3] * bf_hi(xv.y);
+          o[4] += wp[4] * bf_lo(xv.z); o[5] += wp[5] * bf_hi(xv.z); o[6] += wp[6] * bf_lo(xv.w); o[7] += wp[7] * bf_hi(xv.w); }
+        *(uint4*)(xcA + tr * 136 + c0) = make_uint4(pk_bf16(o[0], o[1]), pk_bf16(o[2], o[3]), pk_bf16(o[4], o[5]), pk_bf16(o[6], o[7]));
+        if ((cp >> 2) == h2) {
+#pragma unroll
+          for (int j = 0; j < 8; ++j) xcF[tr * 65 + (c0 - 64 * h2) + j] = o[j]; }
+      }
+    }
+    LBAR();
+    if (tid < 192) ((unsigned*)raw)[(tid >> 6) * 68 + (tid & 63)] = ((unsigned*)raw)[(64 + (tid >> 6)) * 68 + (tid & 63)];
+    if (ti + 1 < 65) prefetch(ti + 1);
+    bf16_t gbv[8];
+#pragma unroll
+    for (int k = 0; k < 8; ++k) { const int t = 64 * ti + 8 * w + k; gbv[k] = t < T ? Z[(size_t)(b * T + t) * LDZE + 4096 + g * 128 + h2 * 64 + lane] : (bf16_t)0; }
+    {
+      f32x4 R[2], I[2];
+#pragma unroll
+      for (int nt = 0; nt < 2; ++nt) { R[nt] = (f32x4){0.f, 0.f, 0.f, 0.f}; I[nt] = (f32x4){0.f, 0.f, 0.f, 0.f}; }
+#pragma unroll
+      for (int kk = 0; kk < 4; ++kk) { const bf16x8 ax = *(const bf16x8*)(xcA + (16 * tt + fr) * 136 + 32 * kk + 8 * fq);
+#pragma unroll
+        for (int nt = 0; nt < 2; ++nt) { R[nt] = MFMA(ax, wa[nt][kk], R[nt]); I[nt] = MFMA(ax, wx[nt][kk], I[nt]); } }
+#pragma unroll
+      for (int nt = 0; nt < 2; ++nt)
+#pragma unroll
+        for (int r = 0; r < 4; ++r) {
+          const int t = 16 * tt + 4 * fq + r, jl = jh * 32 + 16 * nt + fr;
+          const float rg = sigmoidf_(R[nt][r] + ba[nt]), ig = sigmoidf_(I[nt][r] + bx[nt]);
+          const float la = -8.0f * rg * sp[nt];
+          aS[t * 65 + jl] = __builtin_amdgcn_exp2f(la * LOG2E);
+          const float x2 = 2.0f * la, om = x2 > -0.25f ? neg_expm1_small(x2) : 1.0f - __builtin_amdgcn_exp2f(x2 * LOG2E);
+          uS[t * 65 + jl] = __builtin_amdgcn_sqrtf(om) * (ig * xcF[t * 65 + jl]);
+        }
+    }
+    LBAR();
+    const int j = lane, seg = w;
+    float Lk[8], Pk[8];
+    { float P = 1.f, L = 0.f;
+#pragma unroll
+      for (int k = 0; k < 8; ++k) { const float a = aS[(8 * seg + k) * 65 + j], u = uS[(8 * seg + k) * 65 + j]; L = a * L + u; P = a * P; Lk[k] = L; Pk[k] = P; }
+      segP[seg * 64 + j] = P; segL[seg * 64 + j] = L; }
+    LBAR();
+    { float hin = hst[cur * 64 + j];
+#pragma unroll
+      for (int sI = 0; sI < 7; ++sI) if (sI < seg) hin = segP[sI * 64 + j] * hin + segL[sI * 64 + j];
+#pragma unroll
+      for (int k = 0; k < 8; ++k) {
+        const float hv = Lk[k] + Pk[k] * hin; const int t = 64 * ti + 8 * seg + k;
+        if (k == 7 && seg == 7) hst[(cur ^ 1) * 64 + j] = hv;
+        if (t < T) { bf16_t* gp = Z + (size_t)(b * T + t) * LDZE + 4096 + g * 128 + h2 * 64 + j; const float x = bf2f(gbv[k]);
           const float ge = x * sigmoidf_(1.5957691216057308f * (x + 0.044715f * x * x * x)); *gp = f2bf(hv * ge); }
       }
     }
@@ -971,7 +1212,7 @@
   __shared__ int s_item;
   unsigned* ctr = (unsigned*)(p.ws + OFF_CTR);
   bf16_t* Zo = (bf16_t*)(p.ws + OFF_Z); bf16_t* QR = (bf16_t*)(p.ws + OFF_QRAW); bf16_t* KV = (bf16_t*)(p.ws + OFF_KVRAW);
-  bf16_t* KR = (bf16_t*)(p.ws + OFF_KR); bf16_t* Y = (bf16_t*)(p.ws + OFF_YO);
+  bf16_t* KR = (bf16_t*)(p.ws + OFF_KR); bf16_t* Y = (bf16_t*)(p.ws + OFF_XN);
   const float* FC = (const float*)(p.ws + OFF_FCUM);
   for (;;) {
     __syncthreads();
@@ -988,26 +1229,6 @@
   }
 }
 
-__device__ __forceinline__ void tail_norm(const Params& p, int nslab, bool first, float* __restrict__ ss, bf16_t* __restrict__ hb) {
-  const int tid = otid(); const int lane = tid & 63, wave = (obid() * NT + tid) >> 6;
-  if (wave < 128) {
-    const int r = 32768 + wave; float* hp = hrow(p, r); const float* src = first ? xrow(p, r) : hp;
-    float4 v[4];
-#pragma unroll
-    for (int i = 0; i < 4; ++i) v[i] = *(const float4*)(src + i * 256 + lane * 4);
-    const float* sl = (const float*)(p.ws + OFF_SLAB) + (size_t)wave * 1024 + lane * 4;
-    for (int sI = 0; sI < nslab; ++sI)
-#pragma unroll
-      for (int i = 0; i < 4; ++i) { const float4 a = *(const float4*)(sl + (size_t)sI * 131072 + i * 256); v[i].x += a.x; v[i].y += a.y; v[i].z += a.z; v[i].w += a.w; }
-    float sq = 0.f;
-#pragma unroll
-    for (int i = 0; i < 4; ++i) { sq += v[i].x * v[i].x + v[i].y * v[i].y + v[i].z * v[i].z + v[i].w * v[i].w; *(float4*)(hp + i * 256 + lane * 4) = v[i];
-      uint2 w; w.x = pk_bf16(v[i].x, v[i].y); w.y = pk_bf16(v[i].z, v[i].w); *(uint2*)(hb + (size_t)r * 1024 + i * 256 + lane * 4) = w; }
-    sq = wave_sum(sq);
-    if (lane == 0) ss[r] = sq;
-  }
-}
-
 template <class Epi>
 __device__ __forceinline__ void run_gemm(unsigned char* smem, const bf16_t* A, int lda, const bf16_t* Bt, int N, int K, const Epi& E) {
   pg8::Gemm g{A, Bt, MP, N, K, lda, K};
@@ -1016,10 +1237,10 @@
 }
 
 template <bool FIRST>
-__device__ __forceinline__ void run_gemm_res(const Params& p, unsigned char* smem, const bf16_t* A, int lda, const bf16_t* Bt, int K, float* ss, bf16_t* hb) {
+__device__ __forceinline__ void run_gemm_res(const Params& p, unsigned char* smem, const bf16_t* A, int lda, const bf16_t* Bt, int K) {
   { pg8::Gemm g{A, Bt, 32768, 1024, K, lda, K};
     pg8::StaticOrder S; S.init(32768, 1024, (int)gridDim.x, obid());
-    pg8::gemm_phase<pg8::EpiRes<FIRST>, pg8::StaticOrder, true, true>((PG8_LAS unsigned char*)smem, g, S, pg8::EpiRes<FIRST>{&p, ss, hb}); }
+    pg8::gemm_phase<pg8::EpiRes<FIRST>, pg8::StaticOrder, true, true>((PG8_LAS unsigned char*)smem, g, S, pg8::EpiRes<FIRST>{&p}); }
   { const int c = obid(), ks = c >> 2;
     pg8::TailOrder TS{c, 4 * (K >> 8), 128};
     pg8::Gemm g{A + ks * 256, Bt + ks * 256, MP, 1024, 256, lda, K};
@@ -1035,13 +1256,11 @@
   if (threadIdx.x == 0) xb_words = make_uint4(0u, 0u, 0u, 0u);
   unsigned* barw = (unsigned*)(ws + OFF_BAR);
   if (blockIdx.x == 0) { for (int i = threadIdx.x; i < XCD_BAR_WORDS; i += NT) barw[i] = 0u; if (threadIdx.x == 0) *(unsigned*)(ws + OFF_CTR) = 0u; }
-  float* SS = (float*)(ws + OFF_SS);
-  for (int i = blockIdx.x * NT + threadIdx.x; i < 3 * MP; i += gridDim.x * NT) SS[i] = 0.f;
   wconv(smem, p.ev_w_in, (bf16_t*)(ws + OFF_WINE), 1024, 5128, 5376, 1, 1);
   wconv(smem, p.ev_w_out, (bf16_t*)(ws + OFF_WOUTE), 2048, 1024, 1024, 0, 1);
-  wconv(smem, p.w_ff1, (bf16_t*)(ws + OFF_FF1), 1024, 4096, 4096, 0, 2, p.mlp_ln);
+  wconv(smem, p.w_ff1, (bf16_t*)(ws + OFF_FF1), 1024, 4096, 4096, 0, 2);
   wconv(smem, p.w_ff2, (bf16_t*)(ws + OFF_FF2), 4096, 1024, 1024, 0, 2);
-  wconv(smem, p.od_w_in, (bf16_t*)(ws + OFF_WINO), 1024, 2216, 2304, 0, 1, p.od_ln);
+  wconv(smem, p.od_w_in, (bf16_t*)(ws + OFF_WINO), 1024, 2216, 2304, 0, 1);
   wconv(smem, p.od_w_uq, (bf16_t*)(ws + OFF_WUQ), 384, 768, 768, 0, 1);
   wconv(smem, p.od_w_ukv, (bf16_t*)(ws + OFF_WUKV), 256, 1024, 1024, 0, 1);
   wconv(smem, p.od_w_out, (bf16_t*)(ws + OFF_WOUTO), 1024, 1024, 1024, 0, 1);
@@ -1051,47 +1270,43 @@
   grid.sync();
   (void)xcd_barrier_post(barw, (volatile LAS unsigned*)&xb_words);
 #define GSYNC() do { XcdBarrier xb_; xb_.bar = (unsigned*)(p.ws + OFF_BAR); xb_.x = xb_xcc_id(); xb_.st = (volatile LAS unsigned*)&xb_words; xcd_barrier(xb_); } while (0)
-  run_gemm(smem, XN, 1024, (const bf16_t*)(ws + OFF_WINE), 5376, 1024, pg8::EpiZ<0>{Z, LDZE, 5120, GATES, nullptr});
+  run_gemm(smem, XN, 1024, (const bf16_t*)(ws + OFF_WINE), 5376, 1024, pg8::EpiZ<0>{Z, LDZE, 5120, GATES});
   GSYNC();
   {
-    __shared__ unsigned hbar_cnt[2];
-    const int tid = otid(), half = tid >> 8, lt = tid & 255;
-    __syncthreads(); if (tid < 2) hbar_cnt[tid] = 0u; __syncthreads();
-    unsigned hgen = 0u; unsigned* hcnt = &hbar_cnt[half];
     const int G = (int)gridDim.x;
-    for (int pr = obid(); pr < 128; pr += G) mlstm_item(p, smem + half * HALF_LDS, 2 * pr + half, lt, hcnt, hgen);
+    for (int pr = obid(); pr < 128; pr += G) mlstm_item8(p, smem, pr);
     { const int b0 = obid();
-      for (int pr = b0 >= 128 ? b0 : b0 + G * ((127 - b0) / G + 1); pr < 256; pr += G) rglru_item(p, smem + half * HALF_LDS, 2 * (pr - 128) + half, lt, hcnt, hgen); }
+      for (int pr = b0 >= 128 ? b0 : b0 + G * ((127 - b0) / G + 1); pr < 256; pr += G) rglru_item8(p, smem, pr - 128); }
   }
   GSYNC();
   anorm_phase(p);
   GSYNC();
-  run_gemm_res<true>(p, smem, Z + 3072, LDZE, (const bf16_t*)(ws + OFF_WOUTE), 2048, SS, XN);
+  run_gemm_res<true>(p, smem, Z + 3072, LDZE, (const bf16_t*)(ws + OFF_WOUTE), 2048);
   GSYNC();
   for (int layer = 0; layer < 2; ++layer) {
     if (layer == 1) {
-      tail_norm(p, 16, false, SS + MP, XN);
+      norm_phase(p, p.od_ln, 0, 16);
       GSYNC();
-      run_gemm(smem, XN, 1024, (const bf16_t*)(ws + OFF_WINO), 2304, 1024, pg8::EpiZ<0>{Z, LDZO, 2208, GATES, SS + MP});
+      run_gemm(smem, XN, 1024, (const bf16_t*)(ws + OFF_WINO), 2304, 1024, pg8::EpiZ<0>{Z, LDZO, 2208, GATES});
       GSYNC();
       oddprep_phase(p);
       GSYNC();
-      run_gemm(smem, Z, LDZO, (const bf16_t*)(ws + OFF_WUQ), 768, 384, pg8::EpiZ<0>{(bf16_t*)(ws + OFF_QRAW), 768, 1 << 30, nullptr, nullptr});
-      run_gemm(smem, Z + 384, LDZO, (const bf16_t*)(ws + OFF_WUKV), 1024, 256, pg8::EpiZ<0>{(bf16_t*)(ws + OFF_KVRAW), 1024, 1 << 30, nullptr, nullptr});
+      run_gemm(smem, Z, LDZO, (const bf16_t*)(ws + OFF_WUQ), 768, 384, pg8::EpiZ<0>{(bf16_t*)(ws + OFF_QRAW), 768, 1 << 30, nullptr});
+      run_gemm(smem, Z + 384, LDZO, (const bf16_t*)(ws + OFF_WUKV), 1024, 256, pg8::EpiZ<0>{(bf16_t*)(ws + OFF_KVRAW), 1024, 1 << 30, nullptr});
       for (int it = obid(); it < 64; it += gridDim.x) fcum_item(p, smem, it);
       GSYNC();
       headprep_phase(p);
       GSYNC();
       attn_phase(p, smem);
       GSYNC();
-      run_gemm_res<false>(p, smem, (const bf16_t*)(ws + OFF_YO), 1024, (const bf16_t*)(ws + OFF_WOUTO), 1024, SS + 2 * MP, XN);
+      run_gemm_res<false>(p, smem, XN, 1024, (const bf16_t*)(ws + OFF_WOUTO), 1024);
       GSYNC();
     }
-    tail_norm(p, layer ? 4 : 8, layer == 0, SS + (layer ? 2 * MP : 0), XN);
+    norm_phase(p, p.mlp_ln + layer * 1024, layer ? 0 : 2, layer ? 4 : 8);
     GSYNC();
-    run_gemm(smem, XN, 1024, (const bf16_t*)(ws + OFF_FF1) + (size_t)layer * 4096 * 1024, 4096, 1024, pg8::EpiZ<1>{Z, 4096, 1 << 30, nullptr, SS + (layer ? 2 * MP : 0)});
+    run_gemm(smem, XN, 1024, (const bf16_t*)(ws + OFF_FF1) + (size_t)layer * 4096 * 1024, 4096, 1024, pg8::EpiZ<1>{Z, 4096, 1 << 30, nullptr});
     GSYNC();
-    run_gemm_res<false>(p, smem, Z, 4096, (const bf16_t*)(ws + OFF_FF2) + (size_t)layer * 4096 * 1024, 4096, layer ? nullptr : SS + MP, XN);
+    run_gemm_res<false>(p, smem, Z, 4096, (const bf16_t*)(ws + OFF_FF2) + (size_t)layer * 4096 * 1024, 4096);
     GSYNC();
   }
   {
```

After: 3.702 ms. About the same (-1.7%).
